# Optimization experiments

Measured on AMD Instinct MI355X. Metric: run time of the kernel, lower is better.

## Reference

```python
import jax, jax.numpy as jnp
from jax import lax
import numpy as np

D_MODEL = 1024
BATCH = 8
SEQ = 2048
DEPTH = 4

CHUNK = 64
MIX_W = D_MODEL // 2
SB_HEAD_DIM = 64
SB_HEADS = MIX_W // SB_HEAD_DIM
SB_BLOCK = 128
RWKV_HEAD_DIM = 64
RWKV_HEADS = MIX_W // RWKV_HEAD_DIM
DECAY_LORA = 64
ICL_LORA = 64
GATE_LORA = 128
RWKV_IN = 3 * MIX_W + DECAY_LORA + ICL_LORA + GATE_LORA
HGRN_EXPAND = 128
HGRN_HEADS = MIX_W // HGRN_EXPAND
N_BRANCH = 3
IN_COLS = 3 * MIX_W + RWKV_IN + 4 * MIX_W + N_BRANCH * D_MODEL
D_FF = -(-(8 * D_MODEL) // (3 * 256)) * 256
ALPHA = (2 * DEPTH) ** 0.25
BETA = (8 * DEPTH) ** -0.25
LN_EPS = 1e-5
RWKV_GN_EPS = 64e-5
RMS_EPS = 1e-6


F32 = jnp.float32


def _split(p, sizes):
    idx = [int(i) for i in np.cumsum(sizes)[:-1]]
    return jnp.split(p, idx, axis=-1)


def _heads(z, n):
    return z.reshape(*z.shape[:-1], n, z.shape[-1] // n)


def _layer_norm(x, g, b):
    xf = x.astype(F32)
    mu = jnp.mean(xf, -1, keepdims=True)
    var = jnp.mean(jnp.square(xf - mu), -1, keepdims=True)
    return ((xf - mu) * lax.rsqrt(var + LN_EPS)).astype(x.dtype) * g + b


def _token_shift(p):
    return jnp.pad(p[:, :-1], ((0, 0), (1, 0), (0, 0)))


def stick_breaking_attention(q, k, v):
    B, T, H, Dh = q.shape
    qh = jnp.swapaxes(q, 1, 2).astype(F32) * (Dh ** -0.5)
    kh = jnp.swapaxes(k, 1, 2).astype(F32)
    vh = jnp.swapaxes(v, 1, 2).astype(F32)
    outs = []
    for start in range(0, T, SB_BLOCK):
        end = start + SB_BLOCK
        z = jnp.einsum('bhqd,bhkd->bhqk', qh[:, :, start:end], kh[:, :, :end])
        mask = jnp.arange(end)[None, :] < jnp.arange(start, end)[:, None]
        log_keep = jnp.where(mask, jax.nn.log_sigmoid(-z), 0.0)
        log_after = lax.cumsum(log_keep, axis=3, reverse=True) - log_keep
        w = jnp.where(mask, jnp.exp(jax.nn.log_sigmoid(z) + log_after), 0.0)
        outs.append(jnp.einsum('bhqk,bhkd->bhqd', w, vh[:, :, :end]))
    o = jnp.concatenate(outs, axis=2)
    return jnp.swapaxes(o, 1, 2).reshape(B, T, H * Dh)


def _rwkv7_scan(r, decay, k, v, kk, a):
    B, T, H, N = r.shape

    def step(S, inp):
        r_t, w_t, k_t, v_t, kk_t, a_t = inp
        sa = jnp.einsum('bhvk,bhk->bhv', S, -kk_t)
        S = (S * w_t[:, :, None, :] + sa[..., None] * (kk_t * a_t)[:, :, None, :]
             + v_t[..., None] * k_t[:, :, None, :])
        return S, jnp.einsum('bhvk,bhk->bhv', S, r_t)

    xs = tuple(jnp.moveaxis(z, 1, 0) for z in (r, decay, k, v, kk, a))
    _, ys = lax.scan(step, jnp.zeros((B, H, N, N), F32), xs)
    return jnp.moveaxis(ys, 0, 1)


def rwkv7_time_mix(p, mu, w0, w_up, a0, a_up, g_up, k_k, k_a, r_k, gn_g, gn_b):
    B, T, _ = p.shape
    p = p + (_token_shift(p) - p) * mu
    r, k, v, wd, ad, gd = _split(p, [MIX_W] * 3 + [DECAY_LORA, ICL_LORA, GATE_LORA])
    w = -jax.nn.softplus(-(w0 + jnp.tanh(wd) @ w_up)) - 0.5
    decay = jnp.exp(-jnp.exp(w.astype(F32)))
    a = jax.nn.sigmoid(a0 + ad @ a_up)
    g = jax.nn.sigmoid(gd) @ g_up
    hs = lambda z: _heads(z, RWKV_HEADS).astype(F32)
    kk = hs(k * k_k)
    kk = kk * lax.rsqrt(jnp.maximum(jnp.sum(kk * kk, -1, keepdims=True), 1e-24))
    k = k * (1 + (a - 1) * k_a)
    rh, kh, vh = hs(r), hs(k), hs(v)
    y = _rwkv7_scan(rh, hs(decay), kh, vh, kk, hs(a))
    mu_y = jnp.mean(y, -1, keepdims=True)
    var_y = jnp.mean(jnp.square(y - mu_y), -1, keepdims=True)
    y = ((y - mu_y) * lax.rsqrt(var_y + RWKV_GN_EPS)).reshape(B, T, MIX_W) * gn_g + gn_b
    bonus = jnp.sum(rh * kh * _heads(r_k, RWKV_HEADS).astype(F32), -1, keepdims=True) * vh
    return (y + bonus.reshape(B, T, MIX_W)) * g


def _hgrn2_chunked(q, k, v, log_f):
    B, T, H, Dk = q.shape
    Dv = v.shape[-1]
    NC = T // CHUNK
    to_c = lambda z: z.reshape(B, NC, CHUNK, H, z.shape[-1]).transpose(1, 0, 3, 2, 4)
    tri = jnp.tril(jnp.ones((CHUNK, CHUNK), bool))

    def chunk_step(S, inp):
        qc, kc, vc, lfc = inp
        b = jnp.cumsum(lfc, axis=2)
        rel = b[:, :, :, None, :] - b[:, :, None, :, :]
        dec = jnp.exp(jnp.where(tri[:, :, None], rel, -jnp.inf))
        scores = jnp.einsum('bhtc,bhsc,bhtsc->bhts', qc, kc, dec)
        o = (jnp.einsum('bhts,bhsv->bhtv', scores, vc)
             + jnp.einsum('bhtc,bhcv->bhtv', qc * jnp.exp(b), S))
        b_last = b[:, :, -1:, :]
        S = (jnp.exp(b_last[:, :, 0, :])[..., None] * S
             + jnp.einsum('bhsc,bhsv->bhcv', kc * jnp.exp(b_last - b), vc))
        return S, o

    xs = tuple(to_c(z.astype(F32)) for z in (q, k, v, log_f))
    _, outs = lax.scan(chunk_step, jnp.zeros((B, H, Dk, Dv), F32), xs)
    return outs.transpose(1, 0, 3, 2, 4).reshape(B, T, H, Dv)


def hgrn2_mix(q, f, i, g, lb, norm_g):
    B, T, _ = q.shape
    fgate = lb + (1 - lb) * jax.nn.sigmoid(f.astype(F32))
    hs = lambda z: _heads(z, HGRN_HEADS)
    o = _hgrn2_chunked(hs(q), hs(1 - fgate), hs(jax.nn.silu(i)), hs(jnp.log(fgate)))
    o = o * lax.rsqrt(jnp.mean(jnp.square(o), -1, keepdims=True) + RMS_EPS)
    return o.reshape(B, T, MIX_W) * norm_g * jax.nn.silu(g)


def _swiglu(h, w_in, w_out):
    a, b = jnp.split(h @ w_in, 2, axis=-1)
    return (jax.nn.silu(a) * b) @ w_out


def setup_inputs(seed: int = 0) -> dict:
    key = jax.random.key(seed)
    ks = jax.random.split(key, 26)
    n = lambda k, s, sc: jax.random.normal(k, s, F32) * sc
    return {
        'x': n(ks[0], (BATCH, SEQ, D_MODEL), 1.0),
        'ln_in_g': 1.0 + n(ks[1], (D_MODEL,), 0.02),
        'ln_in_b': n(ks[2], (D_MODEL,), 0.02),
        'w_in': n(ks[3], (DEPTH, D_MODEL, IN_COLS), D_MODEL ** -0.5),
        'rwkv_mu': jax.random.uniform(ks[4], (DEPTH, RWKV_IN), F32),
        'rwkv_w0': n(ks[5], (DEPTH, MIX_W), 0.5),
        'rwkv_w_up': n(ks[6], (DEPTH, DECAY_LORA, MIX_W), DECAY_LORA ** -0.5),
        'rwkv_a0': n(ks[7], (DEPTH, MIX_W), 0.1),
        'rwkv_a_up': n(ks[8], (DEPTH, ICL_LORA, MIX_W), ICL_LORA ** -0.5),
        'rwkv_g_up': n(ks[9], (DEPTH, GATE_LORA, MIX_W), GATE_LORA ** -0.5),
        'rwkv_k_k': 0.85 + n(ks[10], (DEPTH, MIX_W), 0.05),
        'rwkv_k_a': 1.0 + n(ks[11], (DEPTH, MIX_W), 0.05),
        'rwkv_r_k': n(ks[12], (DEPTH, MIX_W), 0.1),
        'rwkv_ln_g': 1.0 + n(ks[13], (DEPTH, MIX_W), 0.02),
        'rwkv_ln_b': n(ks[14], (DEPTH, MIX_W), 0.02),
        'hgrn_lb_logits': 1.0 + n(ks[15], (DEPTH, MIX_W), 0.1),
        'hgrn_norm_g': 1.0 + n(ks[16], (DEPTH, MIX_W), 0.02),
        'w_branch_up': n(ks[17], (DEPTH, N_BRANCH, MIX_W, D_MODEL), MIX_W ** -0.5),
        'w_out': n(ks[18], (DEPTH, D_MODEL, D_MODEL), BETA * D_MODEL ** -0.5),
        'ln1_g': 1.0 + n(ks[19], (DEPTH, D_MODEL), 0.02),
        'ln1_b': n(ks[20], (DEPTH, D_MODEL), 0.02),
        'w_ffn_in': n(ks[21], (DEPTH, D_MODEL, 2 * D_FF), D_MODEL ** -0.5),
        'w_ffn_out': n(ks[22], (DEPTH, D_FF, D_MODEL), BETA * D_FF ** -0.5),
        'ln2_g': 1.0 + n(ks[23], (DEPTH, D_MODEL), 0.02),
        'ln2_b': n(ks[24], (DEPTH, D_MODEL), 0.02),
    }


def reference(x, ln_in_g, ln_in_b, w_in, rwkv_mu, rwkv_w0, rwkv_w_up, rwkv_a0, rwkv_a_up,
              rwkv_g_up, rwkv_k_k, rwkv_k_a, rwkv_r_k, rwkv_ln_g, rwkv_ln_b, hgrn_lb_logits,
              hgrn_norm_g, w_branch_up, w_out, ln1_g, ln1_b, w_ffn_in, w_ffn_out, ln2_g, ln2_b):
    B, T, _ = x.shape
    h = _layer_norm(x, ln_in_g, ln_in_b)
    lb_p = jax.nn.softmax(hgrn_lb_logits.astype(F32), axis=0)
    lower_bounds = jnp.cumsum(lb_p, axis=0) - lb_p[0:1]
    for l in range(DEPTH):
        p = h @ w_in[l]
        q_sb, k_sb, v_sb, p_rw, q_hg, f_hg, i_hg, g_hg, p_gate = _split(
            p, [MIX_W] * 3 + [RWKV_IN] + [MIX_W] * 4 + [N_BRANCH * D_MODEL])
        y_sb = stick_breaking_attention(_heads(q_sb, SB_HEADS), _heads(k_sb, SB_HEADS),
                                        _heads(v_sb, SB_HEADS))
        y_rw = rwkv7_time_mix(p_rw, rwkv_mu[l], rwkv_w0[l], rwkv_w_up[l], rwkv_a0[l],
                              rwkv_a_up[l], rwkv_g_up[l], rwkv_k_k[l], rwkv_k_a[l],
                              rwkv_r_k[l], rwkv_ln_g[l], rwkv_ln_b[l])
        y_hg = hgrn2_mix(q_hg, f_hg, i_hg, g_hg, lower_bounds[l], hgrn_norm_g[l])
        gates = jax.nn.sigmoid(p_gate).reshape(B, T, N_BRANCH, D_MODEL)
        merged = (gates[:, :, 0] * (y_sb @ w_branch_up[l, 0])
                  + gates[:, :, 1] * (y_rw @ w_branch_up[l, 1])
                  + gates[:, :, 2] * (y_hg @ w_branch_up[l, 2]))
        h = _layer_norm(ALPHA * h + merged @ w_out[l], ln1_g[l], ln1_b[l])
        h = _layer_norm(ALPHA * h + _swiglu(h, w_ffn_in[l], w_ffn_out[l]), ln2_g[l], ln2_b[l])
    return h.astype(x.dtype)
```

## Files before the change

kernel.hip:

```cpp
#include <hip/hip_runtime.h>
#include <hip/hip_cooperative_groups.h>
#include <cstdio>
#include <cstdint>
namespace cg = cooperative_groups;

namespace pg8 {
#define PG8_LAS __attribute__((address_space(3)))
typedef unsigned short bf16_t;
typedef short bf16x8 __attribute__((ext_vector_type(8)));
typedef float f32x4 __attribute__((ext_vector_type(4)));
typedef unsigned u32x4 __attribute__((ext_vector_type(4)));
constexpr int BM = 256, BK = 64, HALF = 128, HTB = HALF * BK * 2, STAGE_BYTES = 8 * HTB, NXCD = 8, WGM = 8;

__host__ __device__ __forceinline__ int lds_byte(int r, int c) { const int st = (r >> 4) * 2 + (c >> 5), rr = r & 15, cc = c & 31, ob = rr * 64 + cc * 2; return st * 1024 + (ob ^ (((ob >> 9) & 1) << 5)); }
__host__ __device__ __forceinline__ void stage_rc(int b, int& R, int& C) { const int st = b / 1024, sb = b % 1024, swz = sb ^ (((sb >> 9) & 1) << 5); R = (st >> 1) * 16 + swz / 64; C = (st & 1) * 32 + (swz % 64) / 2; }
__host__ __device__ __forceinline__ int perm32(int rho) { const int n = rho >> 4, i = rho & 15; return 8 * (i >> 2) + 4 * n + (i & 3); }

struct Unit { int pm, pn, koff; };
struct Gemm { const bf16_t* A; const bf16_t* Bt; int M, N, K, lda; };

struct StaticOrder {
    int nM, nN, nwg, G, c;
    __host__ __device__ void init(int M, int N, int G_, int c_) { nM = M / BM; nN = N / BM; nwg = nM * nN; G = G_; c = c_; }
    __host__ __device__ bool next(int i, Unit& u) const {
        const long L = (long)i * G + c; if (L >= nwg) return false;
        int wgid = (int)L; { const int q = nwg / NXCD, r = nwg % NXCD, xcd = wgid % NXCD, off = wgid / NXCD; wgid = (xcd < r ? xcd * (q + 1) : r * (q + 1) + (xcd - r) * q) + off; }
        const int nig = WGM * nN, gid = wgid / nig, fm = gid * WGM, gsz = (nM - fm) < WGM ? (nM - fm) : WGM;
        u.pm = fm + ((wgid % nig) % gsz); u.pn = (wgid % nig) / gsz; u.koff = 0; return true;
    }
    __device__ __forceinline__ void a_ready(const Unit&) const {}
    __device__ __forceinline__ void done(const Unit&) const {}
};
struct BranchOrder {
    int G, c;
    __host__ __device__ bool next(int i, Unit& u) const {
        const int j = i / 3, br = i - 3 * j; const long L = (long)j * G + c; if (L >= 256) return false;
        u.pm = (int)(L >> 2); u.pn = br * 4 + (int)(L & 3); u.koff = br * 512; return true;
    }
    __device__ __forceinline__ void a_ready(const Unit&) const {}
    __device__ __forceinline__ void done(const Unit&) const {}
};

__device__ __forceinline__ unsigned cvt_pk_bf16(float lo, float hi) { unsigned r; asm volatile("v_cvt_pk_bf16_f32 %0, %1, %2" : "=v"(r) : "v"(lo), "v"(hi)); return r; }
__device__ __forceinline__ float bf2f(unsigned short b) { return __uint_as_float((unsigned)b << 16); }
__device__ __forceinline__ float sigmoidf_(float x) { return __builtin_amdgcn_rcpf(1.0f + __expf(-x)); }
__device__ __forceinline__ u32x4 pack8(const f32x4 v0, const f32x4 v1) { u32x4 w; w.x = cvt_pk_bf16(v0[0], v0[1]); w.y = cvt_pk_bf16(v0[2], v0[3]); w.z = cvt_pk_bf16(v1[0], v1[1]); w.w = cvt_pk_bf16(v1[2], v1[3]); return w; }
__device__ __forceinline__ void unpack8(const u32x4 w, f32x4& v0, f32x4& v1) {
    v0[0] = __uint_as_float(w.x << 16); v0[1] = __uint_as_float(w.x & 0xffff0000u); v0[2] = __uint_as_float(w.y << 16); v0[3] = __uint_as_float(w.y & 0xffff0000u);
    v1[0] = __uint_as_float(w.z << 16); v1[1] = __uint_as_float(w.z & 0xffff0000u); v1[2] = __uint_as_float(w.w << 16); v1[3] = __uint_as_float(w.w & 0xffff0000u); }

constexpr int T_SEQ = 2048;
struct Epi1 {
    static constexpr bool PERM = true, AFTER_DRAIN = false;
    bf16_t *QK, *VT, *PRW, *HG, *GATE;
    __device__ __forceinline__ void operator()(const f32x4 (&acc)[2][2][4][2], const Unit& u, int wr, int wc, int fr, int fq) const {
        const int pn = u.pn; const int row0 = u.pm * BM + wr * 64 + fr;
        if (pn == 4 || pn == 5) {
#pragma unroll
            for (int ai = 0; ai < 2; ++ai)
#pragma unroll
                for (int m = 0; m < 4; ++m) { const int row = row0 + ai * HALF + m * 16; const int b = row >> 11, t = row & (T_SEQ - 1);
#pragma unroll
                    for (int bj = 0; bj < 2; ++bj)
#pragma unroll
                        for (int n = 0; n < 2; ++n) { const int cv = (pn - 4) * 256 + bj * HALF + wc * 32 + 8 * fq + 4 * n; const int hh = cv >> 6, d = cv & 63;
                            bf16_t* p = VT + ((size_t)((b * 8 + hh) * 64 + d)) * T_SEQ + t; const f32x4 v = acc[ai][bj][m][n];
                            const unsigned w0 = cvt_pk_bf16(v[0], v[1]), w1 = cvt_pk_bf16(v[2], v[3]);
                            p[0] = (bf16_t)(w0 & 0xffffu); p[T_SEQ] = (bf16_t)(w0 >> 16); p[2 * T_SEQ] = (bf16_t)(w1 & 0xffffu); p[3 * T_SEQ] = (bf16_t)(w1 >> 16); } }
            return;
        }
        bf16_t* base; int ldc, colt; bool sig = false;
        if (pn < 4) { base = QK; ldc = 1024; colt = pn * 256; }
        else if (pn < 13) { base = PRW; ldc = 1792; colt = (pn - 6) * 256; }
        else if (pn < 21) { base = HG; ldc = 2048; colt = (pn - 13) * 256; }
        else { base = GATE; ldc = 3072; colt = (pn - 21) * 256; sig = true; }
        const int col0 = colt + wc * 32 + 8 * fq;
#pragma unroll
        for (int ai = 0; ai < 2; ++ai)
#pragma unroll
            for (int m = 0; m < 4; ++m) { bf16_t* rowp = base + (size_t)(row0 + ai * HALF + m * 16) * ldc + col0;
#pragma unroll
                for (int bj = 0; bj < 2; ++bj) { f32x4 v0 = acc[ai][bj][m][0], v1 = acc[ai][bj][m][1];
                    if (sig) {
#pragma unroll
                        for (int j = 0; j < 4; ++j) { v0[j] = sigmoidf_(v0[j]); v1[j] = sigmoidf_(v1[j]); } }
                    *(u32x4*)(rowp + bj * HALF) = pack8(v0, v1); } }
    }
};
struct EpiLora {
    static constexpr bool PERM = true, AFTER_DRAIN = false;
    float* LWA; bf16_t* LG;
    __device__ __forceinline__ void operator()(const f32x4 (&acc)[2][2][4][2], const Unit& u, int wr, int wc, int fr, int fq) const {
        const int pn = u.pn; const int row0 = u.pm * BM + wr * 64 + fr;
        if (pn < 4) { float* base = LWA + (size_t)row0 * 1024 + pn * 256 + wc * 32 + 8 * fq;
#pragma unroll
            for (int ai = 0; ai < 2; ++ai)
#pragma unroll
                for (int m = 0; m < 4; ++m) { float* p = base + (size_t)(ai * HALF + m * 16) * 1024;
#pragma unroll
                    for (int bj = 0; bj < 2; ++bj) { *(f32x4*)(p + bj * HALF) = acc[ai][bj][m][0]; *(f32x4*)(p + bj * HALF + 4) = acc[ai][bj][m][1]; }
                    asm volatile("" ::: "memory"); }
        } else { bf16_t* base = LG + (size_t)row0 * 512 + (pn - 4) * 256 + wc * 32 + 8 * fq;
#pragma unroll
            for (int ai = 0; ai < 2; ++ai)
#pragma unroll
                for (int m = 0; m < 4; ++m) { bf16_t* p = base + (size_t)(ai * HALF + m * 16) * 512;
#pragma unroll
                    for (int bj = 0; bj < 2; ++bj) *(u32x4*)(p + bj * HALF) = pack8(acc[ai][bj][m][0], acc[ai][bj][m][1]);
                    asm volatile("" ::: "memory"); }
        }
    }
};
struct Epi2 {
    static constexpr bool PERM = true, AFTER_DRAIN = false;
    const bf16_t* GATE; float* MG; bf16_t* MERGED;
    __device__ __forceinline__ void operator()(const f32x4 (&acc)[2][2][4][2], const Unit& u, int wr, int wc, int fr, int fq) const {
        const int br = u.pn >> 2, pc = u.pn & 3; const int row0 = u.pm * BM + wr * 64 + fr; const int col0 = pc * 256 + wc * 32 + 8 * fq;
#pragma unroll
        for (int ai = 0; ai < 2; ++ai)
#pragma unroll
            for (int m = 0; m < 4; ++m) { const size_t row = (size_t)(row0 + ai * HALF + m * 16);
#pragma unroll
                for (int bj = 0; bj < 2; ++bj) { const int col = col0 + bj * HALF;
                    const u32x4 gw = *(const u32x4*)(GATE + row * 3072 + br * 1024 + col); f32x4 g0, g1; unpack8(gw, g0, g1);
                    f32x4 v0 = acc[ai][bj][m][0] * g0, v1 = acc[ai][bj][m][1] * g1; float* mp = MG + row * 1024 + col;
                    if (br > 0) { v0 += *(const f32x4*)mp; v1 += *(const f32x4*)(mp + 4); }
                    if (br < 2) { *(f32x4*)mp = v0; *(f32x4*)(mp + 4) = v1; }
                    else *(u32x4*)(MERGED + row * 1024 + col) = pack8(v0, v1); } }
    }
};
struct Epi3 {
    static constexpr bool PERM = true, AFTER_DRAIN = false;
    const float* H; float* U; float alpha;
    __device__ __forceinline__ void operator()(const f32x4 (&acc)[2][2][4][2], const Unit& u, int wr, int wc, int fr, int fq) const {
        const int row0 = u.pm * BM + wr * 64 + fr; const int col0 = u.pn * 256 + wc * 32 + 8 * fq;
#pragma unroll
        for (int ai = 0; ai < 2; ++ai)
#pragma unroll
            for (int m = 0; m < 4; ++m) { const size_t off = (size_t)(row0 + ai * HALF + m * 16) * 1024 + col0;
#pragma unroll
                for (int bj = 0; bj < 2; ++bj) { const float* hp = H + off + bj * HALF; float* up = U + off + bj * HALF;
                    const f32x4 h0 = *(const f32x4*)hp, h1 = *(const f32x4*)(hp + 4);
                    *(f32x4*)up = h0 * alpha + acc[ai][bj][m][0]; *(f32x4*)(up + 4) = h1 * alpha + acc[ai][bj][m][1]; } }
    }
};
struct Epi4 {
    static constexpr bool PERM = true, AFTER_DRAIN = false;
    bf16_t* ACT;
    __device__ __forceinline__ void operator()(const f32x4 (&acc)[2][2][4][2], const Unit& u, int wr, int wc, int fr, int fq) const {
        const int row0 = u.pm * BM + wr * 64 + fr; const int col0 = u.pn * 128 + wc * 32 + 8 * fq;
#pragma unroll
        for (int ai = 0; ai < 2; ++ai)
#pragma unroll
            for (int m = 0; m < 4; ++m) { f32x4 v0, v1;
#pragma unroll
                for (int j = 0; j < 4; ++j) { const float a0 = acc[ai][0][m][0][j], a1 = acc[ai][0][m][1][j];
                    v0[j] = a0 * sigmoidf_(a0) * acc[ai][1][m][0][j]; v1[j] = a1 * sigmoidf_(a1) * acc[ai][1][m][1][j]; }
                *(u32x4*)(ACT + (size_t)(row0 + ai * HALF + m * 16) * 2816 + col0) = pack8(v0, v1); }
    }
};
template <class Epi, class Sched, bool ALIGN_EPI = false, bool SP2 = false>
__device__ __forceinline__ void gemm_phase(PG8_LAS unsigned char* lds, const Gemm g, const Sched& S, const Epi& E) {
    int tid_o = threadIdx.x; asm volatile("" : "+v"(tid_o));
    const int tid = tid_o, wid = __builtin_amdgcn_readfirstlane(tid >> 6), lane = tid & 63, wr = wid >> 2, wc = wid & 3, fr = lane & 15, fq = lane >> 4;
    const int K = g.K, nt = K / BK;
    unsigned voffA[2], voffB[2];
#pragma unroll
    for (int i = 0; i < 2; ++i) { int R, C; stage_rc(tid * 16 + i * 8192, R, C); const int Rb = Epi::PERM ? ((R & ~31) + perm32(R & 31)) : R;
        voffA[i] = (unsigned)(R * g.lda + C) * 2u; voffB[i] = (unsigned)(Rb * K + C) * 2u; }
    const size_t kstep = (size_t)(BK * 2);
    const size_t hstep = (size_t)HALF * K * 2;
    const size_t tstep = 2 * hstep; const size_t hstepA = (size_t)HALF * g.lda * 2, tstepA = 2 * hstepA;
    const unsigned ldsw = (unsigned)wid * 1024u;
    const int aoff = lds_byte(wr * 64 + fr, fq * 8), boff = lds_byte(wc * 32 + fr, fq * 8);
#define PG8_SA(b, h) (((b) * 2 + (h)) * HTB)
#define PG8_SB(b, h) ((4 + (b) * 2 + (h)) * HTB)
#define PG8_STAGE(bufoff, gbase, voff) do { _Pragma("unroll") for (int _i = 0; _i < 2; ++_i) \
        __builtin_amdgcn_global_load_lds((const unsigned*)((const char*)(gbase) + (voff)[_i]), (PG8_LAS unsigned*)(lds + (bufoff) + ldsw + _i * 8192), 16, 0, 0); } while (0)
#define PG8_LDA(dst, b, h) do { _Pragma("unroll") for (int m = 0; m < 4; ++m) _Pragma("unroll") for (int k = 0; k < 2; ++k) dst[m][k] = *(const PG8_LAS bf16x8*)(lds + PG8_SA(b, h) + aoff + m * 2048 + k * 1024); } while (0)
#define PG8_LDB(dst, b, h) do { _Pragma("unroll") for (int n = 0; n < 2; ++n) _Pragma("unroll") for (int k = 0; k < 2; ++k) dst[n][k] = *(const PG8_LAS bf16x8*)(lds + PG8_SB(b, h) + boff + n * 2048 + k * 1024); } while (0)
#define PG8_MMA(ai, bj, At, Bt) do { __builtin_amdgcn_s_setprio(1); _Pragma("unroll") for (int m = 0; m < 4; ++m) _Pragma("unroll") for (int n = 0; n < 2; ++n) _Pragma("unroll") for (int k = 0; k < 2; ++k) \
        acc[ai][bj][m][n] = __builtin_amdgcn_mfma_f32_16x16x32_bf16(Bt[n][k], At[m][k], acc[ai][bj][m][n], 0, 0, 0); __builtin_amdgcn_s_setprio(0); } while (0)
#define PG8_WAIT_V(n) asm volatile("s_waitcnt vmcnt(" #n ")" ::: "memory")
#define PG8_WAIT_L(n) asm volatile("s_waitcnt lgkmcnt(" #n ")" ::: "memory")
#define PG8_BAR __builtin_amdgcn_s_barrier()
#define PG8_SCHED __builtin_amdgcn_sched_barrier(0)
    Unit cur, nxt; int ui = 0;
    if (!S.next(0, cur)) return;
    f32x4 acc[2][2][4][2];
#pragma unroll
    for (int a = 0; a < 2; ++a)
#pragma unroll
        for (int b = 0; b < 2; ++b)
#pragma unroll
            for (int m = 0; m < 4; ++m)
#pragma unroll
                for (int n = 0; n < 2; ++n) acc[a][b][m][n] = (f32x4){0.f, 0.f, 0.f, 0.f};
    bf16x8 At[4][2], B0[2][2], B1[2][2];
    const char* cA = (const char*)g.A + (size_t)cur.pm * tstepA + (size_t)cur.koff * 2; const char* cB = (const char*)g.Bt + (size_t)cur.pn * tstep;
    S.a_ready(cur);
    if constexpr (SP2) {
        PG8_STAGE(PG8_SB(0, 0), cB, voffB); PG8_STAGE(PG8_SB(0, 1), cB + hstep, voffB); PG8_STAGE(PG8_SA(0, 0), cA, voffA); PG8_STAGE(PG8_SA(0, 1), cA + hstepA, voffA);
        if (wr == 1) PG8_BAR;
        PG8_WAIT_V(2); PG8_BAR;
        PG8_STAGE(PG8_SB(1, 0), cB + kstep, voffB); PG8_STAGE(PG8_SA(1, 0), cA + kstep, voffA); PG8_STAGE(PG8_SB(1, 1), cB + hstep + kstep, voffB);
        PG8_WAIT_V(6); PG8_BAR;
    } else {
        PG8_STAGE(PG8_SB(0, 0), cB, voffB); PG8_STAGE(PG8_SA(0, 0), cA, voffA); PG8_STAGE(PG8_SB(0, 1), cB + hstep, voffB); PG8_STAGE(PG8_SA(0, 1), cA + hstepA, voffA);
        if (wr == 1) PG8_BAR;
        PG8_WAIT_V(4); PG8_BAR;
        PG8_STAGE(PG8_SB(1, 0), cB + kstep, voffB); PG8_STAGE(PG8_SA(1, 0), cA + kstep, voffA); PG8_STAGE(PG8_SB(1, 1), cB + hstep + kstep, voffB);
        PG8_WAIT_V(6); PG8_BAR;
    }
    for (;;) {
        const bool has_next = S.next(ui + 1, nxt);
        const char* nA = has_next ? (const char*)g.A + (size_t)nxt.pm * tstepA + (size_t)nxt.koff * 2 : cA; const char* nB = has_next ? (const char*)g.Bt + (size_t)nxt.pn * tstep : cB;
        for (int t = 0; t < nt; t += 2) {
            const bool last = (t == nt - 2);
            const char* a1 = cA + (size_t)(t + 1) * kstep;
            const char* a2 = last ? nA : cA + (size_t)(t + 2) * kstep; const char* b2 = last ? nB : cB + (size_t)(t + 2) * kstep;
            const char* a3 = a2 + kstep; const char* b3 = b2 + kstep;
            if (last && has_next) S.a_ready(nxt);
            if constexpr (SP2) {
            PG8_LDB(B0, 0, 0); PG8_LDB(B1, 0, 1); PG8_SCHED; PG8_LDA(At, 0, 0); PG8_STAGE(PG8_SA(1, 1), a1 + hstepA, voffA);
            PG8_WAIT_V(8); PG8_WAIT_L(0); PG8_BAR; PG8_MMA(0, 0, At, B0); PG8_MMA(0, 1, At, B1); PG8_BAR; PG8_SCHED;
            PG8_LDA(At, 0, 1); PG8_STAGE(PG8_SB(0, 0), b2, voffB); PG8_STAGE(PG8_SB(0, 1), b2 + hstep, voffB); PG8_STAGE(PG8_SA(0, 0), a2, voffA);
            PG8_WAIT_V(8); PG8_WAIT_L(0); PG8_BAR; PG8_MMA(1, 0, At, B0); PG8_MMA(1, 1, At, B1); PG8_BAR; PG8_SCHED;
            PG8_LDB(B0, 1, 0); PG8_LDB(B1, 1, 1); PG8_SCHED; PG8_LDA(At, 1, 0); PG8_STAGE(PG8_SA(0, 1), a2 + hstepA, voffA);
            PG8_WAIT_V(8); PG8_WAIT_L(0); PG8_BAR; PG8_MMA(0, 0, At, B0); PG8_MMA(0, 1, At, B1); PG8_BAR; PG8_SCHED;
            PG8_LDA(At, 1, 1); PG8_STAGE(PG8_SB(1, 0), b3, voffB); PG8_STAGE(PG8_SB(1, 1), b3 + hstep, voffB); PG8_STAGE(PG8_SA(1, 0), a3, voffA);
            PG8_WAIT_V(8); PG8_WAIT_L(0); PG8_BAR; PG8_MMA(1, 0, At, B0); PG8_MMA(1, 1, At, B1); PG8_BAR; PG8_SCHED;
            } else {
            PG8_LDB(B0, 0, 0); PG8_SCHED; PG8_LDA(At, 0, 0); PG8_STAGE(PG8_SA(1, 1), a1 + hstepA, voffA);
            PG8_WAIT_L(8); PG8_BAR; PG8_WAIT_L(0); PG8_MMA(0, 0, At, B0); PG8_BAR; PG8_SCHED;
            PG8_LDB(B1, 0, 1); PG8_STAGE(PG8_SB(0, 0), b2, voffB);
            PG8_BAR; PG8_WAIT_L(0); PG8_MMA(0, 1, At, B1); PG8_BAR;
            PG8_LDA(At, 0, 1); PG8_STAGE(PG8_SA(0, 0), a2, voffA);
            PG8_BAR; PG8_WAIT_L(0); PG8_MMA(1, 0, At, B0); PG8_BAR; PG8_SCHED;
            PG8_STAGE(PG8_SB(0, 1), b2 + hstep, voffB);
            PG8_WAIT_V(6); PG8_BAR; PG8_MMA(1, 1, At, B1); PG8_BAR;
            PG8_LDB(B0, 1, 0); PG8_SCHED; PG8_LDA(At, 1, 0); PG8_STAGE(PG8_SA(0, 1), a2 + hstepA, voffA);
            PG8_WAIT_L(8); PG8_BAR; PG8_WAIT_L(0); PG8_MMA(0, 0, At, B0); PG8_BAR; PG8_SCHED;
            PG8_LDB(B1, 1, 1); PG8_STAGE(PG8_SB(1, 0), b3, voffB);
            PG8_BAR; PG8_WAIT_L(0); PG8_MMA(0, 1, At, B1); PG8_BAR;
            PG8_LDA(At, 1, 1); PG8_STAGE(PG8_SA(1, 0), a3, voffA);
            PG8_BAR; PG8_WAIT_L(0); PG8_MMA(1, 0, At, B0); PG8_BAR; PG8_SCHED;
            PG8_STAGE(PG8_SB(1, 1), b3 + hstep, voffB);
            PG8_WAIT_V(6); PG8_BAR; PG8_MMA(1, 1, At, B1); PG8_BAR;
            }
        }
        if constexpr (ALIGN_EPI) { if (wr == 0) PG8_BAR; }
        if constexpr (!Epi::AFTER_DRAIN) { E(acc, cur, wr, wc, fr, fq); S.done(cur); }
        if (!has_next) break;
#pragma unroll
        for (int a = 0; a < 2; ++a)
#pragma unroll
            for (int b = 0; b < 2; ++b)
#pragma unroll
                for (int m = 0; m < 4; ++m)
#pragma unroll
                    for (int n = 0; n < 2; ++n) acc[a][b][m][n] = (f32x4){0.f, 0.f, 0.f, 0.f};
        cur = nxt; cA = nA; cB = nB; ++ui;
        if constexpr (ALIGN_EPI) { if (wr == 1) PG8_BAR; }
    }
    PG8_WAIT_V(0);
    if constexpr (!ALIGN_EPI) { if (wr == 0) PG8_BAR; }
    PG8_BAR;
    if constexpr (Epi::AFTER_DRAIN) { E.fused(acc, cur, wr, wc, fr, fq, lds, wid, lane); S.done(cur); }
#undef PG8_SA
#undef PG8_SB
#undef PG8_STAGE
#undef PG8_LDA
#undef PG8_LDB
#undef PG8_MMA
#undef PG8_WAIT_V
#undef PG8_WAIT_L
#undef PG8_BAR
#undef PG8_SCHED
}
}

typedef unsigned short bf16;
typedef short bf16x8 __attribute__((ext_vector_type(8)));
typedef float f32x4 __attribute__((ext_vector_type(4)));
typedef float f32x16 __attribute__((ext_vector_type(16)));
typedef unsigned v4u __attribute__((ext_vector_type(4)));
#define LAS __attribute__((address_space(3)))
constexpr int NB = 8, TS = 2048, M = NB * TS, D = 1024, DEPTH = 4, MIXW = 512, RWIN = 1792, INC = 8448, DFF = 2816;
constexpr float ALPHA = 1.681792830507429f;
constexpr float LN_EPS = 1e-5f, GN_EPS = 64e-5f, RMS_EPS = 1e-6f;
constexpr size_t MiB = 1u << 20;
constexpr size_t WS_WIN = 1 * MiB, WS_WUP = 18 * MiB, WS_WOUT = 21 * MiB, WS_WFI = 23 * MiB, WS_WFO = 34 * MiB, WS_WLORA = 40 * MiB, WS_BON = 41 * MiB;
constexpr size_t WS_H = 42 * MiB, WS_HB = 106 * MiB, WS_QK = 138 * MiB, WS_VT = 170 * MiB, WS_HG = 186 * MiB, WS_PRW = 250 * MiB, WS_GATE = 306 * MiB;
constexpr size_t WS_Y = 402 * MiB, WS_T = 450 * MiB, WS_LWA = 458 * MiB, WS_END = 522 * MiB;
constexpr size_t WS_LG = 138 * MiB, WS_YRAW = 154 * MiB, WS_MG = 138 * MiB, WS_MERGED = 202 * MiB, WS_U = 250 * MiB, WS_ACT = 314 * MiB;
constexpr int LDS_BYTES = 147456;
constexpr int NWAVES = 8;

struct Args { const float* in[25]; float* out; unsigned char* ws; };

__device__ __forceinline__ float bf2f(bf16 b) { return __uint_as_float((unsigned)b << 16); }
__device__ __forceinline__ bf16 f2bf(float f) { return (bf16)(pg8::cvt_pk_bf16(f, 0.f) & 0xffffu); }
__device__ __forceinline__ float sigm(float x) { return __builtin_amdgcn_rcpf(1.0f + __expf(-x)); }
__device__ __forceinline__ float wave_sum(float v) {
#pragma unroll
    for (int o = 1; o < 64; o <<= 1) v += __shfl_xor(v, o);
    return v;
}
template <int CTRL> __device__ __forceinline__ float dppf(float x) { return __builtin_bit_cast(float, __builtin_amdgcn_update_dpp(0, __builtin_bit_cast(int, x), CTRL, 0xF, 0xF, true)); }
__device__ __forceinline__ float row16_sum(float x) {
    x += dppf<0xB1>(x); x += dppf<0x4E>(x); x += dppf<0x141>(x); x += dppf<0x140>(x); return x;
}
#define LDS_WAIT() asm volatile("s_waitcnt lgkmcnt(0)" ::: "memory")

__device__ __forceinline__ void transpose_item(const float* W, int K, int N, bf16* WT, int k0, int n0, int drow0, LAS float* scr, int lane) {
#pragma unroll 8
    for (int i = 0; i < 32; ++i) { const int kk = 2 * i + (lane >> 5); scr[kk * 33 + (lane & 31)] = W[(size_t)(k0 + kk) * N + n0 + (lane & 31)]; }
    LDS_WAIT(); asm volatile("" ::: "memory");
    const int c = lane & 7;
#pragma unroll
    for (int j = 0; j < 4; ++j) { const int n = (lane >> 3) + 8 * j; const LAS float* s = scr + (8 * c) * 33 + n;
        v4u o; o.x = pg8::cvt_pk_bf16(s[0 * 33], s[1 * 33]); o.y = pg8::cvt_pk_bf16(s[2 * 33], s[3 * 33]); o.z = pg8::cvt_pk_bf16(s[4 * 33], s[5 * 33]); o.w = pg8::cvt_pk_bf16(s[6 * 33], s[7 * 33]);
        *(v4u*)(WT + (size_t)(drow0 + n) * K + k0 + 8 * c) = o; }
    LDS_WAIT(); asm volatile("" ::: "memory");
}
__device__ __forceinline__ void conv_weights(const Args& a, int l, LAS unsigned char* lds, int gw, int NGW, int wave, int lane) {
    unsigned char* ws = a.ws;
    LAS float* scr = (LAS float*)(lds + wave * 16384);
    const float* Win = a.in[3] + (size_t)l * D * INC; const float* Wup = a.in[17] + (size_t)l * 3 * MIXW * D; const float* Wout = a.in[18] + (size_t)l * D * D;
    const float* Wfi = a.in[21] + (size_t)l * D * 2 * DFF; const float* Wfo = a.in[22] + (size_t)l * DFF * D;
    constexpr int I_IN = (D / 64) * (INC / 32), I_UP = (MIXW / 64) * (D / 32), I_OUT = (D / 64) * (D / 32), I_FI = (D / 64) * (2 * DFF / 32), I_FO = (DFF / 64) * (D / 32);
    constexpr int NITEMS = I_IN + 3 * I_UP + I_OUT + I_FI + I_FO;
    for (int it = gw; it < NITEMS; it += NGW) {
        int r = it;
        if (r < I_IN) { const int nblk = INC / 32, kb = r / nblk, nb = r % nblk; transpose_item(Win, D, INC, (bf16*)(ws + WS_WIN), 64 * kb, 32 * nb, 32 * nb, scr, lane); continue; } r -= I_IN;
        if (r < 3 * I_UP) { const int br = r / I_UP; r -= br * I_UP; const int nblk = D / 32, kb = r / nblk, nb = r % nblk;
            transpose_item(Wup + (size_t)br * MIXW * D, MIXW, D, (bf16*)(ws + WS_WUP), 64 * kb, 32 * nb, br * D + 32 * nb, scr, lane); continue; } r -= 3 * I_UP;
        if (r < I_OUT) { const int nblk = D / 32, kb = r / nblk, nb = r % nblk; transpose_item(Wout, D, D, (bf16*)(ws + WS_WOUT), 64 * kb, 32 * nb, 32 * nb, scr, lane); continue; } r -= I_OUT;
        if (r < I_FI) { const int nblk = 2 * DFF / 32, kb = r / nblk, nb = r % nblk; const int n0 = 32 * nb; const int half = n0 >= DFF ? 1 : 0, nn = n0 - half * DFF;
            transpose_item(Wfi, D, 2 * DFF, (bf16*)(ws + WS_WFI), 64 * kb, n0, 256 * (nn >> 7) + 128 * half + (nn & 127), scr, lane); continue; } r -= I_FI;
        { const int nblk = D / 32, kb = r / nblk, nb = r % nblk; transpose_item(Wfo, DFF, D, (bf16*)(ws + WS_WFO), 64 * kb, 32 * nb, 32 * nb, scr, lane); }
    }
    const float* wu = a.in[6] + (size_t)l * 64 * MIXW; const float* au = a.in[8] + (size_t)l * 64 * MIXW; const float* gu = a.in[9] + (size_t)l * 128 * MIXW;
    bf16* WL = (bf16*)(ws + WS_WLORA);
    for (int idx = gw * 64 + lane; idx < 1536 * 256; idx += NGW * 64) { const int n = idx >> 8, k = idx & 255; float v = 0.f;
        if (n < 512) { if (k < 64) v = wu[k * MIXW + n]; } else if (n < 1024) { if (k >= 64 && k < 128) v = au[(k - 64) * MIXW + n - 512]; } else { if (k >= 128) v = gu[(k - 128) * MIXW + n - 1024]; }
        WL[idx] = f2bf(v); }
}
__device__ __forceinline__ void ln_rows(const float* src, const float* gam, const float* bet, float* dstf, bf16* dstb, int gw, int NGW, int lane) {
    for (int m = gw; m < M; m += NGW) {
        const f32x4* xr = (const f32x4*)(src + (size_t)m * D) + lane;
        f32x4 v[4]; float s = 0.f;
#pragma unroll
        for (int j = 0; j < 4; ++j) { v[j] = xr[64 * j]; s += (v[j].x + v[j].y) + (v[j].z + v[j].w); }
        const float mean = wave_sum(s) * (1.f / D); float s2 = 0.f;
#pragma unroll
        for (int j = 0; j < 4; ++j) { v[j] = v[j] - mean; s2 += (v[j].x * v[j].x + v[j].y * v[j].y) + (v[j].z * v[j].z + v[j].w * v[j].w); }
        const float rstd = 1.f / sqrtf(wave_sum(s2) * (1.f / D) + LN_EPS);
        f32x4* of = (f32x4*)(dstf + (size_t)m * D) + lane; unsigned long long* ob = (unsigned long long*)(dstb + (size_t)m * D) + lane;
#pragma unroll
        for (int j = 0; j < 4; ++j) { const f32x4 g = ((const f32x4*)gam)[lane + 64 * j], b = ((const f32x4*)bet)[lane + 64 * j]; const f32x4 o = v[j] * rstd * g + b;
            of[64 * j] = o; if (dstb) ob[64 * j] = (unsigned long long)pg8::cvt_pk_bf16(o.x, o.y) | ((unsigned long long)pg8::cvt_pk_bf16(o.z, o.w) << 32); }
    }
}
#define XB_TMO      128
#define XB_XCNT(j)  (256  + 64 * (j))
#define XB_XSUB(j)  (1280 + 64 * (j))
#define XB_XGEN(j)  (2304 + 64 * (j))
#define XB_TOP      3328
#define XB_TOPGEN   3392
#define XCD_BAR_WORDS 3456
#define XB_SPIN_CAP (1u << 18)

__device__ __forceinline__ unsigned xb_ld(unsigned* p)              { return __hip_atomic_load(p, __ATOMIC_RELAXED, __HIP_MEMORY_SCOPE_AGENT); }
__device__ __forceinline__ unsigned xb_add(unsigned* p, unsigned v) { return __hip_atomic_fetch_add(p, v, __ATOMIC_RELAXED, __HIP_MEMORY_SCOPE_AGENT); }
__device__ __forceinline__ unsigned xb_xcc_id() { return (unsigned)__builtin_amdgcn_s_getreg((3 << 11) | 20) & 0xFu; }
#define XB_SPIN(cond, bar) do { unsigned _sp = 0; while (cond) { __builtin_amdgcn_s_sleep(1); \
    if ((++_sp & 255u) == 0u) { if (xb_ld(&(bar)[XB_TMO])) break; if (_sp > XB_SPIN_CAP) { atomicAdd(&(bar)[XB_TMO], 1u); break; } } } } while (0)

struct XcdBarrier {
    unsigned* bar; unsigned x;
    volatile LAS unsigned* st;
};

__device__ __forceinline__ XcdBarrier xcd_barrier_post(unsigned* bar, volatile LAS unsigned* st) {
    XcdBarrier b; b.bar = bar; b.x = xb_xcc_id(); b.st = st;
    if (threadIdx.x == 0) (void)xb_add(&bar[XB_XCNT(b.x)], 1u);
    return b;
}
__device__ __forceinline__ void xcd_barrier_complete(unsigned* bar, unsigned x, unsigned& nloc, unsigned& nx) {
    const unsigned G = gridDim.x * gridDim.y * gridDim.z;
    unsigned sum, cnt, mine, sp = 0u;
    for (;;) {
        sum = 0u; cnt = 0u; mine = 0u;
#pragma unroll
        for (unsigned j = 0; j < 16; ++j) { const unsigned c = xb_ld(&bar[XB_XCNT(j)]); sum += c; cnt += (c > 0u) ? 1u : 0u; mine = (j == x) ? c : mine; }
        if (sum == G) break;
        __builtin_amdgcn_s_sleep(1);
        if ((++sp & 255u) == 0u) { if (xb_ld(&bar[XB_TMO])) break; if (sp > XB_SPIN_CAP) { atomicAdd(&bar[XB_TMO], 1u); break; } }
    }
    nloc = mine > 0u ? mine : 1u; nx = cnt > 0u ? cnt : 1u;
}

__device__ __forceinline__ void xcd_barrier(const XcdBarrier& b) {
    asm volatile("s_waitcnt vmcnt(0)" ::: "memory");
    __syncthreads();
    if (threadIdx.x == 0) {
        unsigned* bar = b.bar;
        __builtin_amdgcn_s_waitcnt(0);
        unsigned nloc = b.st[0], nx = b.st[1];
        if (nloc == 0u) { xcd_barrier_complete(bar, b.x, nloc, nx); b.st[0] = nloc; b.st[1] = nx; }
        const unsigned old = xb_add(&bar[XB_XSUB(b.x)], 1u);
        const unsigned gen = old / nloc;
        if (old + 1u == (gen + 1u) * nloc) {
            __builtin_amdgcn_fence(__ATOMIC_RELEASE, "agent");
            asm volatile("s_waitcnt vmcnt(0)" ::: "memory");
            const unsigned og = xb_add(&bar[XB_TOP], 1u);
            const unsigned tg = og / nx;
            if (og + 1u == (tg + 1u) * nx) xb_add(&bar[XB_TOPGEN], 1u);
            else XB_SPIN(xb_ld(&bar[XB_TOPGEN]) == tg, bar);
            __builtin_amdgcn_fence(__ATOMIC_ACQUIRE, "agent");
            xb_add(&bar[XB_XGEN(b.x)], 1u);
            asm volatile("s_waitcnt vmcnt(0)" ::: "memory");
        } else {
            XB_SPIN(xb_ld(&bar[XB_XGEN(b.x)]) == gen, bar);
            __builtin_amdgcn_fence(__ATOMIC_ACQUIRE, "agent");
            asm volatile("s_waitcnt vmcnt(0)" ::: "memory");
        }
    }
    __syncthreads();
}
__device__ __forceinline__ void prep_lora_in(const Args& a, int l, int gtid, int NT) {
    const bf16* PRW = (const bf16*)(a.ws + WS_PRW); bf16* T = (bf16*)(a.ws + WS_T); const float* mu = a.in[4] + (size_t)l * RWIN + 1536;
    for (int idx = gtid; idx < M * 256; idx += NT) { const int t = idx >> 8, c = idx & 255; const bf16* p = PRW + (size_t)t * RWIN + 1536 + c;
        const float x = bf2f(p[0]); const float xp = (t & (TS - 1)) ? bf2f(p[-RWIN]) : 0.f; const float v = x + (xp - x) * mu[c];
        float o; if (c < 64) o = 1.f - 2.f * __builtin_amdgcn_rcpf(1.f + __expf(2.f * v)); else if (c < 128) o = v; else o = sigm(v);
        T[idx] = f2bf(o); }
}
__device__ __forceinline__ void hgrn_scan(const Args& a, int l, int u, LAS unsigned char* lds, int tid) {
    const int b = u >> 5, h = (u >> 3) & 3, vq = u & 7;
    const bf16* HG = (const bf16*)(a.ws + WS_HG); bf16* Y = (bf16*)(a.ws + WS_Y);
    LAS float* buf0 = (LAS float*)lds; LAS float* ob0 = (LAS float*)(lds + 102400);
    const bool prod = tid >= 256; const int ptid = tid & 255;
    float lb = 0.f; const int ch = ptid & 127;
    if (prod) { const float* lg = a.in[15] + h * 128 + ch; const float l0 = lg[0], l1 = lg[MIXW], l2 = lg[2 * MIXW], l3 = lg[3 * MIXW];
        const float mx = fmaxf(fmaxf(l0, l1), fmaxf(l2, l3)); const float e0 = __expf(l0 - mx), e1 = __expf(l1 - mx), e2 = __expf(l2 - mx), e3 = __expf(l3 - mx);
        const float num = (l >= 1 ? e1 : 0.f) + (l >= 2 ? e2 : 0.f) + (l >= 3 ? e3 : 0.f); lb = num / (e0 + e1 + e2 + e3); }
    const int vr = ptid >> 4, kq = ptid & 15;
    f32x4 S0 = {0.f, 0.f, 0.f, 0.f}, S1 = {0.f, 0.f, 0.f, 0.f};
    bf16 rq[16], rf[16], ri[2];
    const bf16* pq = HG + ((size_t)b * TS + (ptid >> 7)) * 2048 + h * 128 + ch;
    const bf16* pi = HG + ((size_t)b * TS + (ptid >> 4)) * 2048 + 1024 + h * 128 + vq * 16 + (ptid & 15);
#define HG_LOAD(cn) do { const size_t ro = (size_t)(cn) * 32 * 2048; _Pragma("unroll") for (int j = 0; j < 16; ++j) { rq[j] = pq[ro + (size_t)j * 2 * 2048]; rf[j] = pq[ro + (size_t)j * 2 * 2048 + 512]; } \
        _Pragma("unroll") for (int j = 0; j < 2; ++j) ri[j] = pi[ro + (size_t)j * 16 * 2048]; } while (0)
    if (prod) HG_LOAD(0);
    __syncthreads();
#pragma unroll 1
    for (int c = -1; c < TS / 32; ++c) {
        if (prod) {
            if (c + 1 < TS / 32) { LAS float* bp = buf0 + ((c + 1) & 1) * 12800;
#pragma unroll
                for (int j = 0; j < 16; ++j) { const int tt = (ptid >> 7) + 2 * j; const float q = bf2f(rq[j]), f = bf2f(rf[j]); const float fg = lb + (1.f - lb) * sigm(f);
                    bp[tt * 400 + ch] = fg; bp[tt * 400 + 128 + ch] = 1.f - fg; bp[tt * 400 + 256 + ch] = q; }
#pragma unroll
                for (int j = 0; j < 2; ++j) { const int tt = (ptid >> 4) + 16 * j; const float iv = bf2f(ri[j]); bp[tt * 400 + 384 + (ptid & 15)] = iv * sigm(iv); }
                if (c + 2 < TS / 32) HG_LOAD(c + 2); }
            if (c >= 1) { const LAS float* op = ob0 + ((c - 1) & 1) * 512; const size_t t0 = (size_t)b * TS + (size_t)(c - 1) * 32;
#pragma unroll
                for (int j = 0; j < 2; ++j) { const int idx = ptid + 256 * j, tt = idx >> 4, vc = idx & 15; Y[(t0 + tt) * 1536 + 1024 + h * 128 + vq * 16 + vc] = f2bf(op[idx]); } }
        } else if (c >= 0) {
            const LAS float* bp = buf0 + (c & 1) * 12800 + 8 * kq; LAS float* op = ob0 + (c & 1) * 512;
            f32x4 f0 = *(const LAS f32x4*)bp, f1 = *(const LAS f32x4*)(bp + 4), k0 = *(const LAS f32x4*)(bp + 128), k1 = *(const LAS f32x4*)(bp + 132), q0 = *(const LAS f32x4*)(bp + 256), q1 = *(const LAS f32x4*)(bp + 260);
            float v = bp[384 - 8 * kq + vr];
#pragma unroll 4
            for (int tt = 0; tt < 32; ++tt) { const LAS float* p = bp + (tt < 31 ? tt + 1 : tt) * 400;
                const f32x4 nf0 = *(const LAS f32x4*)p, nf1 = *(const LAS f32x4*)(p + 4), nk0 = *(const LAS f32x4*)(p + 128), nk1 = *(const LAS f32x4*)(p + 132), nq0 = *(const LAS f32x4*)(p + 256), nq1 = *(const LAS f32x4*)(p + 260);
                const float nv = p[384 - 8 * kq + vr];
                S0 = f0 * S0 + k0 * v; S1 = f1 * S1 + k1 * v;
                const f32x4 pr = S0 * q0 + S1 * q1; const float o = row16_sum((pr.x + pr.y) + (pr.z + pr.w));
                if (kq == 0) op[tt * 16 + vr] = o;
                f0 = nf0; f1 = nf1; k0 = nk0; k1 = nk1; q0 = nq0; q1 = nq1; v = nv; }
        }
        __syncthreads();
    }
#undef HG_LOAD
    if (prod) { const LAS float* op = ob0 + ((TS / 32 - 1) & 1) * 512; const size_t t0 = (size_t)b * TS + (size_t)(TS / 32 - 1) * 32;
#pragma unroll
        for (int j = 0; j < 2; ++j) { const int idx = ptid + 256 * j, tt = idx >> 4, vc = idx & 15; Y[(t0 + tt) * 1536 + 1024 + h * 128 + vq * 16 + vc] = f2bf(op[idx]); } }
    __syncthreads();
}
__device__ __forceinline__ void rwkv_scan(const Args& a, int l, int u, LAS unsigned char* lds, int tid) {
    const int b = u >> 5, h = (u >> 2) & 7, qt = u & 3;
    const bf16* PRW = (const bf16*)(a.ws + WS_PRW); const float* LWA = (const float*)(a.ws + WS_LWA); float* YRAW = (float*)(a.ws + WS_YRAW); float* BON = (float*)(a.ws + WS_BON);
    LAS float* buf0 = (LAS float*)lds; LAS float* ob0 = (LAS float*)(lds + 86016);
    const bool prod = tid >= 256; const int ptid = tid & 255; const int lane = tid & 63;
    const int ch = ptid & 63, cc = h * 64 + ch;
    float mu_r = 0.f, mu_k = 0.f, mu_v = 0.f, w0 = 0.f, a0 = 0.f, kkc = 0.f, kac = 0.f, rkc = 0.f;
    if (prod) { const float* mu = a.in[4] + (size_t)l * RWIN; mu_r = mu[cc]; mu_k = mu[512 + cc]; mu_v = mu[1024 + cc];
        w0 = a.in[5][l * MIXW + cc]; a0 = a.in[7][l * MIXW + cc]; kkc = a.in[10][l * MIXW + cc]; kac = a.in[11][l * MIXW + cc]; rkc = a.in[12][l * MIXW + cc]; }
    const int vr = ptid >> 4, kq = ptid & 15;
    f32x4 S = {0.f, 0.f, 0.f, 0.f};
    bf16 xr[8], xrp[8], xk[8], xkp[8], xv[8], xvp[8]; float xlw[8], xla[8];
    const size_t trow = (size_t)b * TS + (ptid >> 6);
    const bf16* pr_ = PRW + trow * RWIN + cc; const float* pl_ = LWA + trow * 1024 + cc;
#define RW_LOAD(cn) do { _Pragma("unroll") for (int j = 0; j < 8; ++j) { const size_t ro = (size_t)((cn) * 32 + 4 * j); const bf16* row = pr_ + ro * RWIN; \
        xr[j] = row[0]; xk[j] = row[512]; xv[j] = row[1024]; xrp[j] = row[-RWIN]; xkp[j] = row[512 - RWIN]; xvp[j] = row[1024 - RWIN]; xlw[j] = pl_[ro * 1024]; xla[j] = pl_[ro * 1024 + 512]; } } while (0)
    if (prod) RW_LOAD(0);
    __syncthreads();
#pragma unroll 1
    for (int c = -1; c < TS / 32; ++c) {
        if (prod) {
            if (c + 1 < TS / 32) { LAS float* bp = buf0 + ((c + 1) & 1) * 10752; const size_t t0 = (size_t)b * TS + (size_t)(c + 1) * 32;
#pragma unroll
                for (int j = 0; j < 8; ++j) { const int tt = (ptid >> 6) + 4 * j; const size_t t = t0 + tt; const bool first = ((c + 1) * 32 + tt) == 0;
                    float r = bf2f(xr[j]), k = bf2f(xk[j]), v = bf2f(xv[j]);
                    const float rp = first ? 0.f : bf2f(xrp[j]), kp_ = first ? 0.f : bf2f(xkp[j]), vp = first ? 0.f : bf2f(xvp[j]);
                    r += (rp - r) * mu_r; k += (kp_ - k) * mu_k; v += (vp - v) * mu_v;
                    const float x = w0 + xlw[j]; const float sp = fmaxf(-x, 0.f) + __logf(1.f + __expf(-fabsf(x))); const float dec = __expf(-__expf(-sp - 0.5f));
                    const float av = sigm(a0 + xla[j]);
                    float kk = k * kkc; const float ss = wave_sum(kk * kk); kk *= rsqrtf(fmaxf(ss, 1e-24f));
                    const float kp = k * (1.f + (av - 1.f) * kac);
                    const float bon = wave_sum(r * kp * rkc); if (qt == 0 && lane == 0) BON[t * 8 + h] = bon;
                    LAS float* rec = bp + tt * 336; rec[ch] = kk; rec[64 + ch] = dec; rec[128 + ch] = kk * av; rec[192 + ch] = kp; rec[256 + ch] = r;
                    if ((ch >> 4) == qt) rec[320 + (ch & 15)] = v; }
                if (c + 2 < TS / 32) RW_LOAD(c + 2); }
            if (c >= 1) { const LAS float* op = ob0 + ((c - 1) & 1) * 512; const size_t t0 = (size_t)b * TS + (size_t)(c - 1) * 32;
#pragma unroll
                for (int j = 0; j < 2; ++j) { const int idx = ptid + 256 * j, tt = idx >> 4, vc = idx & 15; YRAW[(t0 + tt) * MIXW + h * 64 + qt * 16 + vc] = op[idx]; } }
        } else if (c >= 0) {
            const LAS float* bp = buf0 + (c & 1) * 10752 + 4 * kq; LAS float* op = ob0 + (c & 1) * 512;
            f32x4 kk4 = *(const LAS f32x4*)bp, w4 = *(const LAS f32x4*)(bp + 64), ka4 = *(const LAS f32x4*)(bp + 128), kp4 = *(const LAS f32x4*)(bp + 192), r4 = *(const LAS f32x4*)(bp + 256);
            float v = bp[320 - 4 * kq + vr];
#pragma unroll 4
            for (int tt = 0; tt < 32; ++tt) { const LAS float* p = bp + (tt < 31 ? tt + 1 : tt) * 336;
                const f32x4 nkk4 = *(const LAS f32x4*)p, nw4 = *(const LAS f32x4*)(p + 64), nka4 = *(const LAS f32x4*)(p + 128), nkp4 = *(const LAS f32x4*)(p + 192), nr4 = *(const LAS f32x4*)(p + 256);
                const float nv = p[320 - 4 * kq + vr];
                const f32x4 d1 = S * kk4; const float sa = row16_sum((d1.x + d1.y) + (d1.z + d1.w));
                S = S * w4 + (kp4 * v - ka4 * sa);
                const f32x4 d2 = S * r4; const float y = row16_sum((d2.x + d2.y) + (d2.z + d2.w));
                if (kq == 0) op[tt * 16 + vr] = y;
                kk4 = nkk4; w4 = nw4; ka4 = nka4; kp4 = nkp4; r4 = nr4; v = nv; }
        }
        __syncthreads();
    }
#undef RW_LOAD
    if (prod) { const LAS float* op = ob0 + ((TS / 32 - 1) & 1) * 512; const size_t t0 = (size_t)b * TS + (size_t)(TS / 32 - 1) * 32;
#pragma unroll
        for (int j = 0; j < 2; ++j) { const int idx = ptid + 256 * j, tt = idx >> 4, vc = idx & 15; YRAW[(t0 + tt) * MIXW + h * 64 + qt * 16 + vc] = op[idx]; } }
    __syncthreads();
}
__device__ __forceinline__ void sb_attn_unit(const bf16* QK, const bf16* VT, bf16* Y, int b, int h, int qb, int lane) {
    const int ql = lane & 31, hi = lane >> 5; const int q0 = qb * 32;
    const bf16* qp = QK + ((size_t)(b * TS + q0 + ql) * 1024 + h * 64 + 8 * hi);
    bf16x8 qf[4];
#pragma unroll
    for (int ks = 0; ks < 4; ++ks) qf[ks] = *(const bf16x8*)(qp + 16 * ks);
    const int kperm = 16 * ((ql >> 2) & 1) + 4 * (ql >> 3) + (ql & 3);
    const bf16* kbase = QK + ((size_t)(b * TS + kperm) * 1024 + 512 + h * 64 + 8 * hi);
    const bf16* vbase = VT + ((size_t)((b * 8 + h) * 64 + ql)) * TS + 16 * hi;
    f32x16 o0, o1;
#pragma unroll
    for (int i = 0; i < 16; ++i) { o0[i] = 0.f; o1[i] = 0.f; }
    float carry = 0.f;
    bf16x8 kf[4];
#pragma unroll
    for (int ks = 0; ks < 4; ++ks) kf[ks] = *(const bf16x8*)(kbase + (size_t)q0 * 1024 + 16 * ks);
#pragma unroll 1
    for (int st = qb; st >= 0; --st) {
        const int k0 = st * 32;
        bf16x8 vb[4];
#pragma unroll
        for (int mm = 0; mm < 2; ++mm) { vb[2 * mm] = *(const bf16x8*)(vbase + k0 + 8 * mm); vb[2 * mm + 1] = *(const bf16x8*)(vbase + (size_t)32 * TS + k0 + 8 * mm); }
        f32x16 s;
#pragma unroll
        for (int i = 0; i < 16; ++i) s[i] = 0.f;
#pragma unroll
        for (int ks = 0; ks < 4; ++ks) s = __builtin_amdgcn_mfma_f32_32x32x16_bf16(kf[ks], qf[ks], s, 0, 0, 0);
        if (st > 0) {
#pragma unroll
            for (int ks = 0; ks < 4; ++ks) kf[ks] = *(const bf16x8*)(kbase + (size_t)(k0 - 32) * 1024 + 16 * ks);
        }
        const bool diag = (st == qb);
        float lk[16], zl[16]; float tot = 0.f;
#pragma unroll
        for (int i = 0; i < 16; ++i) { const float z = s[i] * 0.125f; const float sp = fmaxf(z, 0.f) + __logf(1.f + __expf(-fabsf(z)));
            const bool ok = !diag || (16 * hi + i < ql); lk[i] = ok ? -sp : 0.f; zl[i] = ok ? z - sp : -1e30f; tot += lk[i]; }
        const float other = __shfl_xor(tot, 32);
        float run = carry + (hi ? 0.f : other);
        float w[16];
#pragma unroll
        for (int i = 15; i >= 0; --i) { w[i] = __expf(zl[i] + run); run += lk[i]; }
        carry += tot + other;
#pragma unroll
        for (int mm = 0; mm < 2; ++mm) {
            v4u pk; pk.x = pg8::cvt_pk_bf16(w[8 * mm], w[8 * mm + 1]); pk.y = pg8::cvt_pk_bf16(w[8 * mm + 2], w[8 * mm + 3]); pk.z = pg8::cvt_pk_bf16(w[8 * mm + 4], w[8 * mm + 5]); pk.w = pg8::cvt_pk_bf16(w[8 * mm + 6], w[8 * mm + 7]);
            const bf16x8 pa = __builtin_bit_cast(bf16x8, pk);
            o0 = __builtin_amdgcn_mfma_f32_32x32x16_bf16(pa, vb[2 * mm], o0, 0, 0, 0);
            o1 = __builtin_amdgcn_mfma_f32_32x32x16_bf16(pa, vb[2 * mm + 1], o1, 0, 0, 0);
        }
        if (!__any(carry > -80.f)) break;
    }
    bf16* yp = Y + (size_t)(b * TS + q0 + 4 * hi) * 1536 + h * 64 + ql;
#pragma unroll
    for (int i = 0; i < 16; ++i) { const int row = (i & 3) + 8 * (i >> 2); yp[(size_t)row * 1536] = f2bf(o0[i]); yp[(size_t)row * 1536 + 32] = f2bf(o1[i]); }
}
__device__ __forceinline__ void post_mix(const Args& a, int l, int gw, int NGW, int lane) {
    const bf16* PRW = (const bf16*)(a.ws + WS_PRW); const float* YRAW = (const float*)(a.ws + WS_YRAW); const float* BON = (const float*)(a.ws + WS_BON);
    const bf16* LG = (const bf16*)(a.ws + WS_LG); const bf16* HG = (const bf16*)(a.ws + WS_HG); bf16* Y = (bf16*)(a.ws + WS_Y);
    const int c = 8 * lane;
    const float* mu = a.in[4] + (size_t)l * RWIN + 1024 + c; const float* gg = a.in[13] + l * MIXW + c; const float* gb = a.in[14] + l * MIXW + c; const float* ng = a.in[16] + l * MIXW + c;
    const f32x4 mu0 = *(const f32x4*)mu, mu1 = *(const f32x4*)(mu + 4), gg0 = *(const f32x4*)gg, gg1 = *(const f32x4*)(gg + 4), gb0 = *(const f32x4*)gb, gb1 = *(const f32x4*)(gb + 4), ng0 = *(const f32x4*)ng, ng1 = *(const f32x4*)(ng + 4);
    for (int t = gw; t < M; t += NGW) {
        {
            f32x4 y0 = *(const f32x4*)(YRAW + (size_t)t * MIXW + c), y1 = *(const f32x4*)(YRAW + (size_t)t * MIXW + c + 4);
            float s = (y0.x + y0.y) + (y0.z + y0.w) + (y1.x + y1.y) + (y1.z + y1.w); s += __shfl_xor(s, 1); s += __shfl_xor(s, 2); s += __shfl_xor(s, 4);
            const float mean = s * (1.f / 64.f); y0 = y0 - mean; y1 = y1 - mean;
            float q = (y0.x * y0.x + y0.y * y0.y) + (y0.z * y0.z + y0.w * y0.w) + (y1.x * y1.x + y1.y * y1.y) + (y1.z * y1.z + y1.w * y1.w); q += __shfl_xor(q, 1); q += __shfl_xor(q, 2); q += __shfl_xor(q, 4);
            const float rstd = rsqrtf(q * (1.f / 64.f) + GN_EPS);
            f32x4 v0, v1, p0, p1; pg8::unpack8(*(const v4u*)(PRW + (size_t)t * RWIN + 1024 + c), v0, v1);
            if (t & (TS - 1)) pg8::unpack8(*(const v4u*)(PRW + (size_t)(t - 1) * RWIN + 1024 + c), p0, p1); else { p0 = (f32x4){0.f, 0.f, 0.f, 0.f}; p1 = p0; }
            v0 = v0 + (p0 - v0) * mu0; v1 = v1 + (p1 - v1) * mu1;
            const float bon = BON[(size_t)t * 8 + (lane >> 3)];
            f32x4 g0, g1; pg8::unpack8(*(const v4u*)(LG + (size_t)t * MIXW + c), g0, g1);
            const f32x4 r0 = ((y0 * rstd * gg0 + gb0) + v0 * bon) * g0, r1 = ((y1 * rstd * gg1 + gb1) + v1 * bon) * g1;
            *(v4u*)(Y + (size_t)t * 1536 + 512 + c) = pg8::pack8(r0, r1);
        }
        {
            f32x4 o0, o1; pg8::unpack8(*(const v4u*)(Y + (size_t)t * 1536 + 1024 + c), o0, o1);
            float q = (o0.x * o0.x + o0.y * o0.y) + (o0.z * o0.z + o0.w * o0.w) + (o1.x * o1.x + o1.y * o1.y) + (o1.z * o1.z + o1.w * o1.w);
            q += __shfl_xor(q, 1); q += __shfl_xor(q, 2); q += __shfl_xor(q, 4); q += __shfl_xor(q, 8);
            const float rs = rsqrtf(q * (1.f / 128.f) + RMS_EPS);
            f32x4 h0, h1; pg8::unpack8(*(const v4u*)(HG + (size_t)t * 2048 + 1536 + c), h0, h1);
#pragma unroll
            for (int j = 0; j < 4; ++j) { h0[j] = h0[j] * sigm(h0[j]); h1[j] = h1[j] * sigm(h1[j]); }
            const f32x4 r0 = o0 * rs * ng0 * h0, r1 = o1 * rs * ng1 * h1;
            *(v4u*)(Y + (size_t)t * 1536 + 1024 + c) = pg8::pack8(r0, r1);
        }
    }
}
#ifndef REP_A
#define REP_A 1
#endif
#ifndef REP_HG
#define REP_HG 1
#endif
#ifndef REP_AT
#define REP_AT 1
#endif
#ifndef REP_B3
#define REP_B3 1
#endif
#ifndef REP_SYNC
#define REP_SYNC 1
#endif
#ifndef REP_CDFG
#define REP_CDFG 1
#endif
__global__ void __launch_bounds__(NWAVES * 64, 2) mk_fwd(Args a_unused) {
    extern __shared__ __attribute__((aligned(16))) unsigned char lds_raw[];
    LAS unsigned char* lds = (LAS unsigned char*)lds_raw;
    cg::grid_group grid = cg::this_grid();
    volatile LAS unsigned* bst = (volatile LAS unsigned*)(lds + LDS_BYTES - 64);
    if (threadIdx.x < 2) bst[threadIdx.x] = 0u;
    __syncthreads();
    { typedef const __attribute__((address_space(4))) Args* KA0; KA0 k0 = (KA0)__builtin_amdgcn_kernarg_segment_ptr(); (void)xcd_barrier_post((unsigned*)k0->ws, bst); }
#define GRID_BAR() do { typedef const __attribute__((address_space(4))) Args* KA1; KA1 k1 = (KA1)__builtin_amdgcn_kernarg_segment_ptr(); asm volatile("" : "+s"(k1)); \
        XcdBarrier xb_; xb_.bar = (unsigned*)k1->ws; xb_.x = xb_xcc_id(); xb_.st = bst; xcd_barrier(xb_); } while (0)
    typedef const __attribute__((address_space(4))) Args* KArgs;
#define PHASE_IDS() int tid = threadIdx.x; asm volatile("" : "+v"(tid)); const int lane = tid & 63, wave = __builtin_amdgcn_readfirstlane(tid >> 6); \
    int G = gridDim.x, bid = blockIdx.x; asm volatile("" : "+s"(G), "+s"(bid)); const int gw = bid * NWAVES + wave, NGW = G * NWAVES; \
    KArgs ka = (KArgs)__builtin_amdgcn_kernarg_segment_ptr(); asm volatile("" : "+s"(ka)); const Args a = *(const Args*)ka; unsigned char* ws = a.ws; \
    float* Hf = (float*)(ws + WS_H); bf16* Hb = (bf16*)(ws + WS_HB); float* U = (float*)(ws + WS_U); (void)lane; (void)gw; (void)NGW; (void)Hf; (void)Hb; (void)U; (void)tid

    { PHASE_IDS(); ln_rows(a.in[0], a.in[1], a.in[2], Hf, Hb, gw, NGW, lane);
    conv_weights(a, 0, lds, gw, NGW, wave, lane); }
    grid.sync();

#pragma unroll 1
    for (int l = 0; l < DEPTH; ++l) {
#ifndef SKIP_PA
        { PHASE_IDS();
        { pg8::Gemm g{Hb, (const bf16*)(ws + WS_WIN), M, INC, D, D}; pg8::StaticOrder S; S.init(M, INC, G, bid);
          pg8::Epi1 E{(bf16*)(ws + WS_QK), (bf16*)(ws + WS_VT), (bf16*)(ws + WS_PRW), (bf16*)(ws + WS_HG), (bf16*)(ws + WS_GATE)};
          for (int rep = 0; rep < REP_A; ++rep) pg8::gemm_phase<pg8::Epi1, pg8::StaticOrder, true, true>(lds, g, S, E); }
        }
#endif
        GRID_BAR();
        for (int rep = 1; rep < REP_SYNC; ++rep) GRID_BAR();
#ifndef SKIP_PB1
        { PHASE_IDS();
        prep_lora_in(a, l, bid * (NWAVES * 64) + tid, G * NWAVES * 64);
        for (int rep = 0; rep < REP_HG; ++rep) for (int u = bid; u < 256; u += G) hgrn_scan(a, l, u, lds, tid);
        for (int rep = 0; rep < REP_AT; ++rep) for (int wu = gw; wu < 4096; wu += NGW) { const int bh = wu & 63, qb = 63 - (wu >> 6); sb_attn_unit((const bf16*)(ws + WS_QK), (const bf16*)(ws + WS_VT), (bf16*)(ws + WS_Y), bh >> 3, bh & 7, qb, lane); }
        }
#endif
        GRID_BAR();
#ifndef SKIP_PB2
        { PHASE_IDS();
        { int Kl = 256; asm volatile("" : "+s"(Kl));
          pg8::Gemm g{(const bf16*)(ws + WS_T), (const bf16*)(ws + WS_WLORA), M, 1536, Kl, Kl}; pg8::StaticOrder S; S.init(M, 1536, G, bid);
          pg8::EpiLora E{(float*)(ws + WS_LWA), (bf16*)(ws + WS_LG)};
          pg8::gemm_phase<pg8::EpiLora, pg8::StaticOrder, true, true>(lds, g, S, E); }
        }
#endif
        GRID_BAR();
#ifndef SKIP_PB3
        { PHASE_IDS();
        for (int rep = 0; rep < REP_B3; ++rep) for (int u = bid; u < 256; u += G) rwkv_scan(a, l, u, lds, tid);
        }
#endif
        GRID_BAR();
#ifndef SKIP_PB4
        { PHASE_IDS();
        post_mix(a, l, gw, NGW, lane);
        }
#endif
        GRID_BAR();
#ifndef SKIP_PC
        { PHASE_IDS();
        { pg8::Gemm g{(const bf16*)(ws + WS_Y), (const bf16*)(ws + WS_WUP), M, 3072, 512, 1536}; pg8::BranchOrder S{G, bid};
          pg8::Epi2 E{(const bf16*)(ws + WS_GATE), (float*)(ws + WS_MG), (bf16*)(ws + WS_MERGED)};
          for (int rep = 0; rep < REP_CDFG; ++rep) pg8::gemm_phase<pg8::Epi2, pg8::BranchOrder, true, true>(lds, g, S, E); }
        }
#endif
        GRID_BAR();
#ifndef SKIP_PD
        { PHASE_IDS();
        { pg8::Gemm g{(const bf16*)(ws + WS_MERGED), (const bf16*)(ws + WS_WOUT), M, D, D, D}; pg8::StaticOrder S; S.init(M, D, G, bid);
          pg8::Epi3 E{Hf, U, ALPHA};
          for (int rep = 0; rep < REP_CDFG; ++rep) pg8::gemm_phase<pg8::Epi3, pg8::StaticOrder, true, true>(lds, g, S, E); }
        }
#endif
        GRID_BAR();
#ifndef SKIP_PE
        { PHASE_IDS();
        ln_rows(U, a.in[19] + l * D, a.in[20] + l * D, Hf, Hb, gw, NGW, lane);
        }
#endif
        GRID_BAR();
#ifndef SKIP_PF
        { PHASE_IDS();
        { pg8::Gemm g{Hb, (const bf16*)(ws + WS_WFI), M, 2 * DFF, D, D}; pg8::StaticOrder S; S.init(M, 2 * DFF, G, bid);
          pg8::Epi4 E{(bf16*)(ws + WS_ACT)};
          for (int rep = 0; rep < REP_CDFG; ++rep) pg8::gemm_phase<pg8::Epi4, pg8::StaticOrder, true, true>(lds, g, S, E); }
        }
#endif
        GRID_BAR();
#ifndef SKIP_PG
        { PHASE_IDS();
        { pg8::Gemm g{(const bf16*)(ws + WS_ACT), (const bf16*)(ws + WS_WFO), M, D, DFF, DFF}; pg8::StaticOrder S; S.init(M, D, G, bid);
          pg8::Epi3 E{Hf, U, ALPHA};
          for (int rep = 0; rep < REP_CDFG; ++rep) pg8::gemm_phase<pg8::Epi3, pg8::StaticOrder, true, true>(lds, g, S, E); }
        }
#endif
        GRID_BAR();
#ifndef SKIP_PH
        { PHASE_IDS();
        if (l + 1 < DEPTH) { ln_rows(U, a.in[23] + l * D, a.in[24] + l * D, Hf, Hb, gw, NGW, lane); conv_weights(a, l + 1, lds, gw, NGW, wave, lane); GRID_BAR(); }
        else ln_rows(U, a.in[23] + l * D, a.in[24] + l * D, a.out, (bf16*)nullptr, gw, NGW, lane);
        }
#endif
    }
}

extern "C" void kernel_launch(void* const* d_in, const int* in_sizes, int n_in, void* d_out, int out_size, void* d_ws, size_t ws_size, hipStream_t stream) {
    static int grid = 0;
    if (grid == 0) {
        if (n_in != 25 || out_size != M * D || ws_size < WS_END) { fprintf(stderr, "kernel_launch: unexpected shapes (n_in %d, out %d, ws %zu < %zu)\n", n_in, out_size, ws_size, (size_t)WS_END); grid = -1; return; }
        int dev = 0, cus = 0, per_cu = 0;
        hipGetDevice(&dev); hipDeviceGetAttribute(&cus, hipDeviceAttributeMultiprocessorCount, dev);
        if (hipFuncSetAttribute((const void*)mk_fwd, hipFuncAttributeMaxDynamicSharedMemorySize, LDS_BYTES) != hipSuccess) { fprintf(stderr, "kernel_launch: hipFuncSetAttribute failed\n"); grid = -1; return; }
        if (hipOccupancyMaxActiveBlocksPerMultiprocessor(&per_cu, (const void*)mk_fwd, NWAVES * 64, LDS_BYTES) != hipSuccess || per_cu < 1) { fprintf(stderr, "kernel_launch: occupancy query says %d\n", per_cu); per_cu = 1; }
        (void)hipGetLastError();
        grid = cus * 1;
    }
    if (grid < 0) return;
    Args a{};
    for (int i = 0; i < 25; ++i) a.in[i] = (const float*)d_in[i];
    a.out = (float*)d_out; a.ws = (unsigned char*)d_ws;
    if (hipMemsetAsync(d_ws, 0, 16384, stream) != hipSuccess) { fprintf(stderr, "kernel_launch: memset of the barrier words failed\n"); return; }
    void* args[] = {&a};
    hipError_t e = hipLaunchCooperativeKernel((const void*)mk_fwd, dim3(grid), dim3(NWAVES * 64), args, LDS_BYTES, stream);
    if (e != hipSuccess) fprintf(stderr, "kernel_launch: cooperative launch failed: %s (grid %d)\n", hipGetErrorString(e), grid);
}
```

Before: 6.393 ms.

## Merge RWKV and HGRN scans into one phase and fold activations into GEMM epilogue

The separate HGRN scan (previously run in the prep phase) and RWKV scan are merged into one scan phase. Within each block, different wave roles act as producer and consumer for both recurrences at once, using a smaller 16-step chunk and a wider per-lane state split, with group sums done through an MFMA. The per-token RWKV preprocessing (decay, kk normalisation, bonus) moves into a new grid-wide rwkv_prep2 phase that packs its results into the LoRA buffer. The HGRN forget gate (with lower bound) and the silu on gate and input are now computed in the input-projection GEMM epilogue. This removes redundant per-chunk work from the serial scans and runs the two scans concurrently, at the cost of an extra grid barrier and more epilogue work.

```diff
diff --git a/kernel.hip b/kernel.hip
--- a/kernel.hip
+++ b/kernel.hip
@@ -52,7 +52,7 @@
 constexpr int T_SEQ = 2048;
 struct Epi1 {
     static constexpr bool PERM = true, AFTER_DRAIN = false;
-    bf16_t *QK, *VT, *PRW, *HG, *GATE;
+    bf16_t *QK, *VT, *PRW, *HG, *GATE; const float* lbl; int layer;
     __device__ __forceinline__ void operator()(const f32x4 (&acc)[2][2][4][2], const Unit& u, int wr, int wc, int fr, int fq) const {
         const int pn = u.pn; const int row0 = u.pm * BM + wr * 64 + fr;
         if (pn == 4 || pn == 5) {
@@ -69,21 +69,38 @@
                             p[0] = (bf16_t)(w0 & 0xffffu); p[T_SEQ] = (bf16_t)(w0 >> 16); p[2 * T_SEQ] = (bf16_t)(w1 & 0xffffu); p[3 * T_SEQ] = (bf16_t)(w1 >> 16); } }
             return;
         }
-        bf16_t* base; int ldc, colt; bool sig = false;
+        bf16_t* base; int ldc, colt; int mode = 0;
         if (pn < 4) { base = QK; ldc = 1024; colt = pn * 256; }
         else if (pn < 13) { base = PRW; ldc = 1792; colt = (pn - 6) * 256; }
-        else if (pn < 21) { base = HG; ldc = 2048; colt = (pn - 13) * 256; }
-        else { base = GATE; ldc = 3072; colt = (pn - 21) * 256; sig = true; }
+        else if (pn < 21) { base = HG; ldc = 2048; colt = (pn - 13) * 256; mode = pn < 15 ? 0 : (pn < 17 ? 3 : 2); }
+        else { base = GATE; ldc = 3072; colt = (pn - 21) * 256; mode = 1; }
         const int col0 = colt + wc * 32 + 8 * fq;
+        f32x4 om[2][2];
+        if (mode == 3) {
+#pragma unroll
+            for (int bj = 0; bj < 2; ++bj)
+#pragma unroll
+                for (int n = 0; n < 2; ++n)
+#pragma unroll
+                    for (int j = 0; j < 4; ++j) { const float* lg = lbl + (col0 - 512 + bj * HALF + 4 * n + j); const float l0 = lg[0], l1 = lg[512], l2 = lg[1024], l3 = lg[1536];
+                        const float mx = fmaxf(fmaxf(l0, l1), fmaxf(l2, l3)); const float e0 = __expf(l0 - mx), e1 = __expf(l1 - mx), e2 = __expf(l2 - mx), e3 = __expf(l3 - mx);
+                        const float num = (layer >= 1 ? e1 : 0.f) + (layer >= 2 ? e2 : 0.f) + (layer >= 3 ? e3 : 0.f); om[bj][n][j] = 1.f - num / (e0 + e1 + e2 + e3); }
+        }
 #pragma unroll
         for (int ai = 0; ai < 2; ++ai)
 #pragma unroll
             for (int m = 0; m < 4; ++m) { bf16_t* rowp = base + (size_t)(row0 + ai * HALF + m * 16) * ldc + col0;
 #pragma unroll
                 for (int bj = 0; bj < 2; ++bj) { f32x4 v0 = acc[ai][bj][m][0], v1 = acc[ai][bj][m][1];
-                    if (sig) {
+                    if (mode == 1) {
 #pragma unroll
                         for (int j = 0; j < 4; ++j) { v0[j] = sigmoidf_(v0[j]); v1[j] = sigmoidf_(v1[j]); } }
+                    else if (mode == 2) {
+#pragma unroll
+                        for (int j = 0; j < 4; ++j) { v0[j] = v0[j] * sigmoidf_(v0[j]); v1[j] = v1[j] * sigmoidf_(v1[j]); } }
+                    else if (mode == 3) {
+#pragma unroll
+                        for (int j = 0; j < 4; ++j) { v0[j] = om[bj][0][j] * sigmoidf_(-v0[j]); v1[j] = om[bj][1][j] * sigmoidf_(-v1[j]); } }
                     *(u32x4*)(rowp + bj * HALF) = pack8(v0, v1); } }
     }
 };
@@ -314,7 +331,7 @@
 #define LDS_WAIT() asm volatile("s_waitcnt lgkmcnt(0)" ::: "memory")
 
 __device__ __forceinline__ void transpose_item(const float* W, int K, int N, bf16* WT, int k0, int n0, int drow0, LAS float* scr, int lane) {
-#pragma unroll 8
+#pragma unroll
     for (int i = 0; i < 32; ++i) { const int kk = 2 * i + (lane >> 5); scr[kk * 33 + (lane & 31)] = W[(size_t)(k0 + kk) * N + n0 + (lane & 31)]; }
     LDS_WAIT(); asm volatile("" ::: "memory");
     const int c = lane & 7;
@@ -437,116 +454,134 @@
         float o; if (c < 64) o = 1.f - 2.f * __builtin_amdgcn_rcpf(1.f + __expf(2.f * v)); else if (c < 128) o = v; else o = sigm(v);
         T[idx] = f2bf(o); }
 }
-__device__ __forceinline__ void hgrn_scan(const Args& a, int l, int u, LAS unsigned char* lds, int tid) {
-    const int b = u >> 5, h = (u >> 3) & 3, vq = u & 7;
+__device__ __forceinline__ void rwkv_prep2(const Args& a, int l, int gw, int NGW, int lane) {
+    const bf16* PRW = (const bf16*)(a.ws + WS_PRW); float* LWA = (float*)(a.ws + WS_LWA); float* BON = (float*)(a.ws + WS_BON);
+    const float* mu = a.in[4] + (size_t)l * RWIN;
+    float mu_r[8], mu_k[8], w0[8], a0[8], kkc[8], kac[8], rkc[8];
+#pragma unroll
+    for (int hh = 0; hh < 8; ++hh) { const int c = hh * 64 + lane; mu_r[hh] = mu[c]; mu_k[hh] = mu[512 + c]; w0[hh] = a.in[5][l * MIXW + c]; a0[hh] = a.in[7][l * MIXW + c];
+        kkc[hh] = a.in[10][l * MIXW + c]; kac[hh] = a.in[11][l * MIXW + c]; rkc[hh] = a.in[12][l * MIXW + c]; }
+    for (int t = gw; t < M; t += NGW) {
+        const bool first = (t & (TS - 1)) == 0; const bf16* row = PRW + (size_t)t * RWIN + lane; float* lrow = LWA + (size_t)t * 1024 + lane;
+        bf16 xr[8], xrp[8], xk[8], xkp[8]; float xlw[8], xla[8];
+#pragma unroll
+        for (int hh = 0; hh < 8; ++hh) { xr[hh] = row[hh * 64]; xrp[hh] = row[hh * 64 - RWIN]; xk[hh] = row[512 + hh * 64]; xkp[hh] = row[512 + hh * 64 - RWIN]; xlw[hh] = lrow[hh * 64]; xla[hh] = lrow[512 + hh * 64]; }
+#pragma unroll
+        for (int hh = 0; hh < 8; ++hh) {
+            float r = bf2f(xr[hh]), k = bf2f(xk[hh]); const float rp = first ? 0.f : bf2f(xrp[hh]), kp_ = first ? 0.f : bf2f(xkp[hh]);
+            r += (rp - r) * mu_r[hh]; k += (kp_ - k) * mu_k[hh];
+            const float x = w0[hh] + xlw[hh]; const float sp = fmaxf(-x, 0.f) + __logf(1.f + __expf(-fabsf(x))); const float ld = -__expf(-sp - 0.5f);
+            const float av = sigm(a0[hh] + xla[hh]);
+            float kk = k * kkc[hh]; const float ss = wave_sum(kk * kk); kk *= rsqrtf(fmaxf(ss, 1e-24f));
+            const float kp = k * (1.f + (av - 1.f) * kac[hh]);
+            const float bon = wave_sum(r * kp * rkc[hh]); if (lane == 0) BON[(size_t)t * 8 + hh] = bon;
+            ((unsigned*)lrow)[hh * 64] = pg8::cvt_pk_bf16(kk, kk * av); ((unsigned*)lrow)[512 + hh * 64] = pg8::cvt_pk_bf16(kp, ld);
+        }
+    }
+}
+__device__ __forceinline__ float grp_sum(float part) {
+    part += dppf<0x128>(part);
+    const f32x4 z = {0.f, 0.f, 0.f, 0.f};
+    const f32x4 r = __builtin_amdgcn_mfma_f32_16x16x4f32(1.0f, part, z, 0, 0, 0);
+    return r[0];
+}
+__device__ __forceinline__ void scan_phase(const Args& a, int l, int u, LAS unsigned char* lds, int tid) {
+    constexpr int CH = 16, NCH = TS / CH;
+    const int wv = tid >> 6, lane = tid & 63;
+    const int role = wv >> 1;
+    const int pt = tid & 127;
+    const int rowi = 8 * (wv & 1) + (lane & 7), ks = lane >> 3;
+    const int rb = u >> 5, rh = (u >> 2) & 7, qt = u & 3;
+    const bf16* PRW = (const bf16*)(a.ws + WS_PRW); const unsigned* LWAu = (const unsigned*)(a.ws + WS_LWA); float* YRAW = (float*)(a.ws + WS_YRAW);
+    LAS float* rwbuf = (LAS float*)lds; LAS float* rwob = (LAS float*)(lds + 43008);
+    const int rch = pt & 63, rcc = rh * 64 + rch;
+    const int hb = u >> 5, hh = (u >> 3) & 3, vq = u & 7;
     const bf16* HG = (const bf16*)(a.ws + WS_HG); bf16* Y = (bf16*)(a.ws + WS_Y);
-    LAS float* buf0 = (LAS float*)lds; LAS float* ob0 = (LAS float*)(lds + 102400);
-    const bool prod = tid >= 256; const int ptid = tid & 255;
-    float lb = 0.f; const int ch = ptid & 127;
-    if (prod) { const float* lg = a.in[15] + h * 128 + ch; const float l0 = lg[0], l1 = lg[MIXW], l2 = lg[2 * MIXW], l3 = lg[3 * MIXW];
-        const float mx = fmaxf(fmaxf(l0, l1), fmaxf(l2, l3)); const float e0 = __expf(l0 - mx), e1 = __expf(l1 - mx), e2 = __expf(l2 - mx), e3 = __expf(l3 - mx);
-        const float num = (l >= 1 ? e1 : 0.f) + (l >= 2 ? e2 : 0.f) + (l >= 3 ? e3 : 0.f); lb = num / (e0 + e1 + e2 + e3); }
-    const int vr = ptid >> 4, kq = ptid & 15;
-    f32x4 S0 = {0.f, 0.f, 0.f, 0.f}, S1 = {0.f, 0.f, 0.f, 0.f};
+    LAS float* hgbuf = (LAS float*)(lds + 45056); LAS float* hgob = (LAS float*)(lds + 96256);
+    float mu_r = 0.f, mu_v = 0.f;
+    if (role == 2) { const float* mu = a.in[4] + (size_t)l * RWIN; mu_r = mu[rcc]; mu_v = mu[1024 + rcc]; }
+    f32x4 S0 = {0.f, 0.f, 0.f, 0.f}, S1 = S0, S2 = S0, S3 = S0;
+    bf16 xr[8], xrp[8], xv[8], xvp[8]; unsigned xp0[8], xp1[8];
     bf16 rq[16], rf[16], ri[2];
-    const bf16* pq = HG + ((size_t)b * TS + (ptid >> 7)) * 2048 + h * 128 + ch;
-    const bf16* pi = HG + ((size_t)b * TS + (ptid >> 4)) * 2048 + 1024 + h * 128 + vq * 16 + (ptid & 15);
-#define HG_LOAD(cn) do { const size_t ro = (size_t)(cn) * 32 * 2048; _Pragma("unroll") for (int j = 0; j < 16; ++j) { rq[j] = pq[ro + (size_t)j * 2 * 2048]; rf[j] = pq[ro + (size_t)j * 2 * 2048 + 512]; } \
-        _Pragma("unroll") for (int j = 0; j < 2; ++j) ri[j] = pi[ro + (size_t)j * 16 * 2048]; } while (0)
-    if (prod) HG_LOAD(0);
+    const bf16* pr_ = PRW + ((size_t)rb * TS + (pt >> 6)) * RWIN + rcc; const unsigned* pl_ = LWAu + ((size_t)rb * TS + (pt >> 6)) * 1024 + rcc;
+    const bf16* pq = HG + ((size_t)hb * TS) * 2048 + hh * 128 + pt;
+    const bf16* pi = HG + ((size_t)hb * TS + (pt >> 4)) * 2048 + 1024 + hh * 128 + vq * 16 + (pt & 15);
+#define RW_LOAD(cn) do { _Pragma("unroll") for (int j = 0; j < 8; ++j) { const size_t ro = (size_t)((cn) * CH + 2 * j); const bf16* row = pr_ + ro * RWIN; \
+        xr[j] = row[0]; xv[j] = row[1024]; xrp[j] = row[-RWIN]; xvp[j] = row[1024 - RWIN]; xp0[j] = pl_[ro * 1024]; xp1[j] = pl_[ro * 1024 + 512]; } } while (0)
+#define HG_LOAD(cn) do { const size_t ro = (size_t)(cn) * CH * 2048; _Pragma("unroll") for (int j = 0; j < 16; ++j) { rq[j] = pq[ro + (size_t)j * 2048]; rf[j] = pq[ro + (size_t)j * 2048 + 512]; } \
+        ri[0] = pi[ro]; ri[1] = pi[ro + (size_t)8 * 2048]; } while (0)
+    if (role == 2) RW_LOAD(0);
+    if (role == 3) HG_LOAD(0);
     __syncthreads();
 #pragma unroll 1
-    for (int c = -1; c < TS / 32; ++c) {
-        if (prod) {
-            if (c + 1 < TS / 32) { LAS float* bp = buf0 + ((c + 1) & 1) * 12800;
-#pragma unroll
-                for (int j = 0; j < 16; ++j) { const int tt = (ptid >> 7) + 2 * j; const float q = bf2f(rq[j]), f = bf2f(rf[j]); const float fg = lb + (1.f - lb) * sigm(f);
-                    bp[tt * 400 + ch] = fg; bp[tt * 400 + 128 + ch] = 1.f - fg; bp[tt * 400 + 256 + ch] = q; }
-#pragma unroll
-                for (int j = 0; j < 2; ++j) { const int tt = (ptid >> 4) + 16 * j; const float iv = bf2f(ri[j]); bp[tt * 400 + 384 + (ptid & 15)] = iv * sigm(iv); }
-                if (c + 2 < TS / 32) HG_LOAD(c + 2); }
-            if (c >= 1) { const LAS float* op = ob0 + ((c - 1) & 1) * 512; const size_t t0 = (size_t)b * TS + (size_t)(c - 1) * 32;
-#pragma unroll
-                for (int j = 0; j < 2; ++j) { const int idx = ptid + 256 * j, tt = idx >> 4, vc = idx & 15; Y[(t0 + tt) * 1536 + 1024 + h * 128 + vq * 16 + vc] = f2bf(op[idx]); } }
-        } else if (c >= 0) {
-            const LAS float* bp = buf0 + (c & 1) * 12800 + 8 * kq; LAS float* op = ob0 + (c & 1) * 512;
-            f32x4 f0 = *(const LAS f32x4*)bp, f1 = *(const LAS f32x4*)(bp + 4), k0 = *(const LAS f32x4*)(bp + 128), k1 = *(const LAS f32x4*)(bp + 132), q0 = *(const LAS f32x4*)(bp + 256), q1 = *(const LAS f32x4*)(bp + 260);
-            float v = bp[384 - 8 * kq + vr];
-#pragma unroll 4
-            for (int tt = 0; tt < 32; ++tt) { const LAS float* p = bp + (tt < 31 ? tt + 1 : tt) * 400;
-                const f32x4 nf0 = *(const LAS f32x4*)p, nf1 = *(const LAS f32x4*)(p + 4), nk0 = *(const LAS f32x4*)(p + 128), nk1 = *(const LAS f32x4*)(p + 132), nq0 = *(const LAS f32x4*)(p + 256), nq1 = *(const LAS f32x4*)(p + 260);
-                const float nv = p[384 - 8 * kq + vr];
-                S0 = f0 * S0 + k0 * v; S1 = f1 * S1 + k1 * v;
-                const f32x4 pr = S0 * q0 + S1 * q1; const float o = row16_sum((pr.x + pr.y) + (pr.z + pr.w));
-                if (kq == 0) op[tt * 16 + vr] = o;
-                f0 = nf0; f1 = nf1; k0 = nk0; k1 = nk1; q0 = nq0; q1 = nq1; v = nv; }
+    for (int c = -1; c < NCH; ++c) {
+        if (role == 2) {
+            if (c + 1 < NCH) { LAS float* bp = rwbuf + ((c + 1) & 1) * (CH * 336);
+#pragma unroll
+                for (int j = 0; j < 8; ++j) { const int tt = (pt >> 6) + 2 * j; const bool first = ((c + 1) * CH + tt) == 0;
+                    float r = bf2f(xr[j]), v = bf2f(xv[j]); const float rp = first ? 0.f : bf2f(xrp[j]), vp = first ? 0.f : bf2f(xvp[j]);
+                    r += (rp - r) * mu_r; v += (vp - v) * mu_v;
+                    LAS float* rec = bp + tt * 336; rec[rch] = __uint_as_float(xp0[j] << 16); rec[64 + rch] = __expf(__uint_as_float(xp1[j] & 0xffff0000u));
+                    rec[128 + rch] = __uint_as_float(xp0[j] & 0xffff0000u); rec[192 + rch] = __uint_as_float(xp1[j] << 16); rec[256 + rch] = r;
+                    if ((rch >> 4) == qt) rec[320 + (rch & 15)] = v; }
+                if (c + 2 < NCH) RW_LOAD(c + 2); }
+            if (c >= 1) {
+#pragma unroll
+                for (int j = 0; j < 2; ++j) { const int idx = pt + 128 * j; YRAW[((size_t)rb * TS + (size_t)(c - 1) * CH + (idx >> 4)) * MIXW + rh * 64 + qt * 16 + (idx & 15)] = rwob[((c - 1) & 1) * 256 + idx]; } }
+        } else if (role == 3) {
+            if (c + 1 < NCH) { LAS float* bp = hgbuf + ((c + 1) & 1) * (CH * 400);
+#pragma unroll
+                for (int j = 0; j < 16; ++j) { bp[j * 400 + 128 + pt] = bf2f(rf[j]); bp[j * 400 + 256 + pt] = bf2f(rq[j]); }
+#pragma unroll
+                for (int j = 0; j < 2; ++j) bp[((pt >> 4) + 8 * j) * 400 + 384 + (pt & 15)] = bf2f(ri[j]);
+                if (c + 2 < NCH) HG_LOAD(c + 2); }
+            if (c >= 1) {
+#pragma unroll
+                for (int j = 0; j < 2; ++j) { const int idx = pt + 128 * j; Y[((size_t)hb * TS + (size_t)(c - 1) * CH + (idx >> 4)) * 1536 + 1024 + hh * 128 + vq * 16 + (idx & 15)] = f2bf(hgob[((c - 1) & 1) * 256 + idx]); } }
+        } else if (role == 0) {
+            if (c >= 0) {
+                const LAS float* bp = rwbuf + (c & 1) * (CH * 336) + 8 * ks; LAS float* op = rwob + (c & 1) * 256;
+                f32x4 kka = *(const LAS f32x4*)bp, kkb = *(const LAS f32x4*)(bp + 4), wa = *(const LAS f32x4*)(bp + 64), wb = *(const LAS f32x4*)(bp + 68), kaa = *(const LAS f32x4*)(bp + 128), kab = *(const LAS f32x4*)(bp + 132),
+                      kpa = *(const LAS f32x4*)(bp + 192), kpb = *(const LAS f32x4*)(bp + 196), ra = *(const LAS f32x4*)(bp + 256), rb4 = *(const LAS f32x4*)(bp + 260);
+                float v = bp[320 - 8 * ks + rowi];
+#pragma unroll 2
+                for (int tt = 0; tt < CH; ++tt) { const LAS float* p = bp + (tt < CH - 1 ? tt + 1 : tt) * 336;
+                    const f32x4 nkka = *(const LAS f32x4*)p, nkkb = *(const LAS f32x4*)(p + 4), nwa = *(const LAS f32x4*)(p + 64), nwb = *(const LAS f32x4*)(p + 68), nkaa = *(const LAS f32x4*)(p + 128), nkab = *(const LAS f32x4*)(p + 132),
+                                nkpa = *(const LAS f32x4*)(p + 192), nkpb = *(const LAS f32x4*)(p + 196), nra = *(const LAS f32x4*)(p + 256), nrb = *(const LAS f32x4*)(p + 260);
+                    const float nv = p[320 - 8 * ks + rowi];
+                    const f32x4 d1 = S0 * kka + S1 * kkb; const float sa = grp_sum((d1.x + d1.y) + (d1.z + d1.w));
+                    S0 = S0 * wa + (kpa * v - kaa * sa); S1 = S1 * wb + (kpb * v - kab * sa);
+                    const f32x4 d2 = S0 * ra + S1 * rb4; const float y = grp_sum((d2.x + d2.y) + (d2.z + d2.w));
+                    if (ks == 0) op[tt * 16 + rowi] = y;
+                    kka = nkka; kkb = nkkb; wa = nwa; wb = nwb; kaa = nkaa; kab = nkab; kpa = nkpa; kpb = nkpb; ra = nra; rb4 = nrb; v = nv; }
+            }
+        } else {
+            if (c >= 0) {
+                const LAS float* bp = hgbuf + (c & 1) * (CH * 400) + 16 * ks; LAS float* op = hgob + (c & 1) * 256;
+                f32x4 k0 = *(const LAS f32x4*)(bp + 128), k1 = *(const LAS f32x4*)(bp + 132), k2 = *(const LAS f32x4*)(bp + 136), k3 = *(const LAS f32x4*)(bp + 140);
+                f32x4 q0 = *(const LAS f32x4*)(bp + 256), q1 = *(const LAS f32x4*)(bp + 260), q2 = *(const LAS f32x4*)(bp + 264), q3 = *(const LAS f32x4*)(bp + 268);
+                float v = bp[384 - 16 * ks + rowi];
+#pragma unroll 2
+                for (int tt = 0; tt < CH; ++tt) { const LAS float* p = bp + (tt < CH - 1 ? tt + 1 : tt) * 400;
+                    const f32x4 nk0 = *(const LAS f32x4*)(p + 128), nk1 = *(const LAS f32x4*)(p + 132), nk2 = *(const LAS f32x4*)(p + 136), nk3 = *(const LAS f32x4*)(p + 140);
+                    const f32x4 nq0 = *(const LAS f32x4*)(p + 256), nq1 = *(const LAS f32x4*)(p + 260), nq2 = *(const LAS f32x4*)(p + 264), nq3 = *(const LAS f32x4*)(p + 268);
+                    const float nv = p[384 - 16 * ks + rowi];
+                    S0 = S0 + k0 * (v - S0); S1 = S1 + k1 * (v - S1); S2 = S2 + k2 * (v - S2); S3 = S3 + k3 * (v - S3);
+                    const f32x4 pr = (S0 * q0 + S1 * q1) + (S2 * q2 + S3 * q3); const float o = grp_sum((pr.x + pr.y) + (pr.z + pr.w));
+                    if (ks == 0) op[tt * 16 + rowi] = o;
+                    k0 = nk0; k1 = nk1; k2 = nk2; k3 = nk3; q0 = nq0; q1 = nq1; q2 = nq2; q3 = nq3; v = nv; }
+            }
         }
         __syncthreads();
     }
+#undef RW_LOAD
 #undef HG_LOAD
-    if (prod) { const LAS float* op = ob0 + ((TS / 32 - 1) & 1) * 512; const size_t t0 = (size_t)b * TS + (size_t)(TS / 32 - 1) * 32;
-#pragma unroll
-        for (int j = 0; j < 2; ++j) { const int idx = ptid + 256 * j, tt = idx >> 4, vc = idx & 15; Y[(t0 + tt) * 1536 + 1024 + h * 128 + vq * 16 + vc] = f2bf(op[idx]); } }
-    __syncthreads();
-}
-__device__ __forceinline__ void rwkv_scan(const Args& a, int l, int u, LAS unsigned char* lds, int tid) {
-    const int b = u >> 5, h = (u >> 2) & 7, qt = u & 3;
-    const bf16* PRW = (const bf16*)(a.ws + WS_PRW); const float* LWA = (const float*)(a.ws + WS_LWA); float* YRAW = (float*)(a.ws + WS_YRAW); float* BON = (float*)(a.ws + WS_BON);
-    LAS float* buf0 = (LAS float*)lds; LAS float* ob0 = (LAS float*)(lds + 86016);
-    const bool prod = tid >= 256; const int ptid = tid & 255; const int lane = tid & 63;
-    const int ch = ptid & 63, cc = h * 64 + ch;
-    float mu_r = 0.f, mu_k = 0.f, mu_v = 0.f, w0 = 0.f, a0 = 0.f, kkc = 0.f, kac = 0.f, rkc = 0.f;
-    if (prod) { const float* mu = a.in[4] + (size_t)l * RWIN; mu_r = mu[cc]; mu_k = mu[512 + cc]; mu_v = mu[1024 + cc];
-        w0 = a.in[5][l * MIXW + cc]; a0 = a.in[7][l * MIXW + cc]; kkc = a.in[10][l * MIXW + cc]; kac = a.in[11][l * MIXW + cc]; rkc = a.in[12][l * MIXW + cc]; }
-    const int vr = ptid >> 4, kq = ptid & 15;
-    f32x4 S = {0.f, 0.f, 0.f, 0.f};
-    bf16 xr[8], xrp[8], xk[8], xkp[8], xv[8], xvp[8]; float xlw[8], xla[8];
-    const size_t trow = (size_t)b * TS + (ptid >> 6);
-    const bf16* pr_ = PRW + trow * RWIN + cc; const float* pl_ = LWA + trow * 1024 + cc;
-#define RW_LOAD(cn) do { _Pragma("unroll") for (int j = 0; j < 8; ++j) { const size_t ro = (size_t)((cn) * 32 + 4 * j); const bf16* row = pr_ + ro * RWIN; \
-        xr[j] = row[0]; xk[j] = row[512]; xv[j] = row[1024]; xrp[j] = row[-RWIN]; xkp[j] = row[512 - RWIN]; xvp[j] = row[1024 - RWIN]; xlw[j] = pl_[ro * 1024]; xla[j] = pl_[ro * 1024 + 512]; } } while (0)
-    if (prod) RW_LOAD(0);
-    __syncthreads();
-#pragma unroll 1
-    for (int c = -1; c < TS / 32; ++c) {
-        if (prod) {
-            if (c + 1 < TS / 32) { LAS float* bp = buf0 + ((c + 1) & 1) * 10752; const size_t t0 = (size_t)b * TS + (size_t)(c + 1) * 32;
-#pragma unroll
-                for (int j = 0; j < 8; ++j) { const int tt = (ptid >> 6) + 4 * j; const size_t t = t0 + tt; const bool first = ((c + 1) * 32 + tt) == 0;
-                    float r = bf2f(xr[j]), k = bf2f(xk[j]), v = bf2f(xv[j]);
-                    const float rp = first ? 0.f : bf2f(xrp[j]), kp_ = first ? 0.f : bf2f(xkp[j]), vp = first ? 0.f : bf2f(xvp[j]);
-                    r += (rp - r) * mu_r; k += (kp_ - k) * mu_k; v += (vp - v) * mu_v;
-                    const float x = w0 + xlw[j]; const float sp = fmaxf(-x, 0.f) + __logf(1.f + __expf(-fabsf(x))); const float dec = __expf(-__expf(-sp - 0.5f));
-                    const float av = sigm(a0 + xla[j]);
-                    float kk = k * kkc; const float ss = wave_sum(kk * kk); kk *= rsqrtf(fmaxf(ss, 1e-24f));
-                    const float kp = k * (1.f + (av - 1.f) * kac);
-                    const float bon = wave_sum(r * kp * rkc); if (qt == 0 && lane == 0) BON[t * 8 + h] = bon;
-                    LAS float* rec = bp + tt * 336; rec[ch] = kk; rec[64 + ch] = dec; rec[128 + ch] = kk * av; rec[192 + ch] = kp; rec[256 + ch] = r;
-                    if ((ch >> 4) == qt) rec[320 + (ch & 15)] = v; }
-                if (c + 2 < TS / 32) RW_LOAD(c + 2); }
-            if (c >= 1) { const LAS float* op = ob0 + ((c - 1) & 1) * 512; const size_t t0 = (size_t)b * TS + (size_t)(c - 1) * 32;
-#pragma unroll
-                for (int j = 0; j < 2; ++j) { const int idx = ptid + 256 * j, tt = idx >> 4, vc = idx & 15; YRAW[(t0 + tt) * MIXW + h * 64 + qt * 16 + vc] = op[idx]; } }
-        } else if (c >= 0) {
-            const LAS float* bp = buf0 + (c & 1) * 10752 + 4 * kq; LAS float* op = ob0 + (c & 1) * 512;
-            f32x4 kk4 = *(const LAS f32x4*)bp, w4 = *(const LAS f32x4*)(bp + 64), ka4 = *(const LAS f32x4*)(bp + 128), kp4 = *(const LAS f32x4*)(bp + 192), r4 = *(const LAS f32x4*)(bp + 256);
-            float v = bp[320 - 4 * kq + vr];
-#pragma unroll 4
-            for (int tt = 0; tt < 32; ++tt) { const LAS float* p = bp + (tt < 31 ? tt + 1 : tt) * 336;
-                const f32x4 nkk4 = *(const LAS f32x4*)p, nw4 = *(const LAS f32x4*)(p + 64), nka4 = *(const LAS f32x4*)(p + 128), nkp4 = *(const LAS f32x4*)(p + 192), nr4 = *(const LAS f32x4*)(p + 256);
-                const float nv = p[320 - 4 * kq + vr];
-                const f32x4 d1 = S * kk4; const float sa = row16_sum((d1.x + d1.y) + (d1.z + d1.w));
-                S = S * w4 + (kp4 * v - ka4 * sa);
-                const f32x4 d2 = S * r4; const float y = row16_sum((d2.x + d2.y) + (d2.z + d2.w));
-                if (kq == 0) op[tt * 16 + vr] = y;
-                kk4 = nkk4; w4 = nw4; ka4 = nka4; kp4 = nkp4; r4 = nr4; v = nv; }
-        }
-        __syncthreads();
-    }
-#undef RW_LOAD
-    if (prod) { const LAS float* op = ob0 + ((TS / 32 - 1) & 1) * 512; const size_t t0 = (size_t)b * TS + (size_t)(TS / 32 - 1) * 32;
-#pragma unroll
-        for (int j = 0; j < 2; ++j) { const int idx = ptid + 256 * j, tt = idx >> 4, vc = idx & 15; YRAW[(t0 + tt) * MIXW + h * 64 + qt * 16 + vc] = op[idx]; } }
+    if (role == 2) {
+#pragma unroll
+        for (int j = 0; j < 2; ++j) { const int idx = pt + 128 * j; YRAW[((size_t)rb * TS + (size_t)(NCH - 1) * CH + (idx >> 4)) * MIXW + rh * 64 + qt * 16 + (idx & 15)] = rwob[((NCH - 1) & 1) * 256 + idx]; } }
+    if (role == 3) {
+#pragma unroll
+        for (int j = 0; j < 2; ++j) { const int idx = pt + 128 * j; Y[((size_t)hb * TS + (size_t)(NCH - 1) * CH + (idx >> 4)) * 1536 + 1024 + hh * 128 + vq * 16 + (idx & 15)] = f2bf(hgob[((NCH - 1) & 1) * 256 + idx]); } }
     __syncthreads();
 }
 __device__ __forceinline__ void sb_attn_unit(const bf16* QK, const bf16* VT, bf16* Y, int b, int h, int qb, int lane) {
@@ -631,8 +666,6 @@
             q += __shfl_xor(q, 1); q += __shfl_xor(q, 2); q += __shfl_xor(q, 4); q += __shfl_xor(q, 8);
             const float rs = rsqrtf(q * (1.f / 128.f) + RMS_EPS);
             f32x4 h0, h1; pg8::unpack8(*(const v4u*)(HG + (size_t)t * 2048 + 1536 + c), h0, h1);
-#pragma unroll
-            for (int j = 0; j < 4; ++j) { h0[j] = h0[j] * sigm(h0[j]); h1[j] = h1[j] * sigm(h1[j]); }
             const f32x4 r0 = o0 * rs * ng0 * h0, r1 = o1 * rs * ng1 * h1;
             *(v4u*)(Y + (size_t)t * 1536 + 1024 + c) = pg8::pack8(r0, r1);
         }
@@ -652,6 +685,15 @@
 #endif
 #ifndef REP_SYNC
 #define REP_SYNC 1
+#endif
+#ifndef REP_LN
+#define REP_LN 1
+#endif
+#ifndef REP_PREP
+#define REP_PREP 1
+#endif
+#ifndef REP_B2
+#define REP_B2 1
 #endif
 #ifndef REP_CDFG
 #define REP_CDFG 1
@@ -681,7 +723,7 @@
 #ifndef SKIP_PA
         { PHASE_IDS();
         { pg8::Gemm g{Hb, (const bf16*)(ws + WS_WIN), M, INC, D, D}; pg8::StaticOrder S; S.init(M, INC, G, bid);
-          pg8::Epi1 E{(bf16*)(ws + WS_QK), (bf16*)(ws + WS_VT), (bf16*)(ws + WS_PRW), (bf16*)(ws + WS_HG), (bf16*)(ws + WS_GATE)};
+          pg8::Epi1 E{(bf16*)(ws + WS_QK), (bf16*)(ws + WS_VT), (bf16*)(ws + WS_PRW), (bf16*)(ws + WS_HG), (bf16*)(ws + WS_GATE), a.in[15], l};
           for (int rep = 0; rep < REP_A; ++rep) pg8::gemm_phase<pg8::Epi1, pg8::StaticOrder, true, true>(lds, g, S, E); }
         }
 #endif
@@ -689,8 +731,7 @@
         for (int rep = 1; rep < REP_SYNC; ++rep) GRID_BAR();
 #ifndef SKIP_PB1
         { PHASE_IDS();
-        prep_lora_in(a, l, bid * (NWAVES * 64) + tid, G * NWAVES * 64);
-        for (int rep = 0; rep < REP_HG; ++rep) for (int u = bid; u < 256; u += G) hgrn_scan(a, l, u, lds, tid);
+        for (int rep = 0; rep < REP_PREP; ++rep) prep_lora_in(a, l, bid * (NWAVES * 64) + tid, G * NWAVES * 64);
         for (int rep = 0; rep < REP_AT; ++rep) for (int wu = gw; wu < 4096; wu += NGW) { const int bh = wu & 63, qb = 63 - (wu >> 6); sb_attn_unit((const bf16*)(ws + WS_QK), (const bf16*)(ws + WS_VT), (bf16*)(ws + WS_Y), bh >> 3, bh & 7, qb, lane); }
         }
 #endif
@@ -700,13 +741,19 @@
         { int Kl = 256; asm volatile("" : "+s"(Kl));
           pg8::Gemm g{(const bf16*)(ws + WS_T), (const bf16*)(ws + WS_WLORA), M, 1536, Kl, Kl}; pg8::StaticOrder S; S.init(M, 1536, G, bid);
           pg8::EpiLora E{(float*)(ws + WS_LWA), (bf16*)(ws + WS_LG)};
-          pg8::gemm_phase<pg8::EpiLora, pg8::StaticOrder, true, true>(lds, g, S, E); }
+          for (int rep = 0; rep < REP_B2; ++rep) pg8::gemm_phase<pg8::EpiLora, pg8::StaticOrder, true, true>(lds, g, S, E); }
+        }
+#endif
+        GRID_BAR();
+#ifndef SKIP_PB2B
+        { PHASE_IDS();
+        rwkv_prep2(a, l, gw, NGW, lane);
         }
 #endif
         GRID_BAR();
 #ifndef SKIP_PB3
         { PHASE_IDS();
-        for (int rep = 0; rep < REP_B3; ++rep) for (int u = bid; u < 256; u += G) rwkv_scan(a, l, u, lds, tid);
+        for (int rep = 0; rep < REP_B3; ++rep) for (int u = bid; u < 256; u += G) scan_phase(a, l, u, lds, tid);
         }
 #endif
         GRID_BAR();
@@ -734,7 +781,7 @@
         GRID_BAR();
 #ifndef SKIP_PE
         { PHASE_IDS();
-        ln_rows(U, a.in[19] + l * D, a.in[20] + l * D, Hf, Hb, gw, NGW, lane);
+        for (int rep = 0; rep < REP_LN; ++rep) ln_rows(U, a.in[19] + l * D, a.in[20] + l * D, Hf, Hb, gw, NGW, lane);
         }
 #endif
         GRID_BAR();
@@ -756,7 +803,7 @@
         GRID_BAR();
 #ifndef SKIP_PH
         { PHASE_IDS();
-        if (l + 1 < DEPTH) { ln_rows(U, a.in[23] + l * D, a.in[24] + l * D, Hf, Hb, gw, NGW, lane); conv_weights(a, l + 1, lds, gw, NGW, wave, lane); GRID_BAR(); }
+        if (l + 1 < DEPTH) { for (int rep = 0; rep < REP_LN; ++rep) { ln_rows(U, a.in[23] + l * D, a.in[24] + l * D, Hf, Hb, gw, NGW, lane); conv_weights(a, l + 1, lds, gw, NGW, wave, lane); } GRID_BAR(); }
         else ln_rows(U, a.in[23] + l * D, a.in[24] + l * D, a.out, (bf16*)nullptr, gw, NGW, lane);
         }
 #endif
```

After: 5.867 ms. 8.2% less time.
